# Optimization experiments

Hardware: AMD Instinct MI355X
Metric: run time of the kernel (lower is better)

The kernel has to match this reference:

```python
"""Two layers of a bidirectional hybrid encoder trunk with sandwich RMSNorm.

Layer 0 (even): one combined input projection feeds two parallel head groups:
  A = bidirectional HGRN2 gated linear recurrence with state expansion (4 heads, chunkwise),
  B = FNet Fourier mixing (real part of 2-D DFT over positions x channels, 4 channel groups).
  Their outputs are concatenated and mapped by one output projection.
Layer 1 (odd): C = windowed grouped-query attention (+-128 tokens) with ALiBi and per-head sink logits,
  evaluated in banded 128-query blocks.
Every layer: x += post_norm(mixer(pre_norm(x))); x += post_norm(swiglu(pre_norm(x))).

Input  x: (BATCH, SEQ, D_MODEL) float32.  Output: (BATCH, SEQ, D_MODEL).
"""
import jax, jax.numpy as jnp
from jax import lax

D_MODEL = 1024
BATCH = 8
SEQ = 2048
DEPTH = 2

EPS = 1e-6
N_EVEN = (DEPTH + 1) // 2
N_ODD = DEPTH // 2

A_HEADS = 4
A_KDIM = 128
A_VDIM = 128
A_FDIM = A_HEADS * A_KDIM
A_WIDTH = A_HEADS * A_VDIM
CHUNK = 32
B_GROUPS = 4
B_GDIM = 128
B_WIDTH = B_GROUPS * B_GDIM
AB_SPLITS = (A_FDIM, 2 * A_FDIM, 3 * A_FDIM, 3 * A_FDIM + A_WIDTH, 3 * A_FDIM + 2 * A_WIDTH)
AB_IN = 3 * A_FDIM + 2 * A_WIDTH + B_WIDTH
AB_OUT = A_WIDTH + B_WIDTH
C_HEADS = 16
C_KV = 4
C_GROUP = C_HEADS // C_KV
C_HDIM = 64
C_QKV = (C_HEADS + 2 * C_KV) * C_HDIM
WINDOW = 128
QBLOCK = 128
D_FF = -(-8 * D_MODEL // (3 * 256)) * 256


def _rmsnorm(x, gain):
    xf = x.astype(jnp.float32)
    y = xf * lax.rsqrt(jnp.mean(xf * xf, axis=-1, keepdims=True) + EPS)
    return (y * gain.astype(jnp.float32)).astype(x.dtype)


def _gla_chunkwise(q, k, v, logf):
    """S_t = diag(f_t) S_{t-1} + k_t v_t^T ; o_t = S_t^T q_t.
    q, k, logf: (B,H,T,K) float32 ; v: (B,H,T,V) float32 -> (B,H,T,V)."""
    b, h, t, dk = q.shape
    dv = v.shape[-1]
    n = t // CHUNK
    q, k, v, logf = (a.reshape(b, h, n, CHUNK, a.shape[-1]) for a in (q, k, v, logf))
    g = jnp.cumsum(logf, axis=3)
    g_ref = g[:, :, :, CHUNK // 2 - 1:CHUNK // 2, :]
    g_last = g[:, :, :, -1:, :]
    qr = q * jnp.exp(g - g_ref)
    kr = k * jnp.exp(g_ref - g)
    scores = jnp.einsum('bhnck,bhnsk->bhncs', qr, kr)
    causal_in_chunk = jnp.tril(jnp.ones((CHUNK, CHUNK), dtype=bool))
    scores = jnp.where(causal_in_chunk, scores, 0.0)
    o_intra = jnp.einsum('bhncs,bhnsv->bhncv', scores, v)
    q_in = q * jnp.exp(g)
    k_out = k * jnp.exp(g_last - g)
    decay = jnp.exp(g_last[:, :, :, 0, :])

    def step(state, xs):
        q_c, k_c, v_c, d_c = xs
        o_c = jnp.einsum('bhck,bhkv->bhcv', q_c, state)
        state = d_c[..., None] * state + jnp.einsum('bhck,bhcv->bhkv', k_c, v_c)
        return state, o_c

    xs = tuple(jnp.moveaxis(a, 2, 0) for a in (q_in, k_out, v, decay))
    s0 = jnp.zeros((b, h, dk, dv), jnp.float32)
    _, o_inter = lax.scan(step, s0, xs)
    o = o_intra + jnp.moveaxis(o_inter, 0, 2)
    return o.reshape(b, h, t, dv)


def _hgrn2_fourier_mixer(hn, w_in, lb, out_gain, w_out):
    """hn: (B,T,D) normalised input; lb: (2, A_FDIM) lower bounds (fwd, bwd)."""
    b, t, _ = hn.shape
    proj = hn @ w_in
    q, zf, zb, iv, gate, u = jnp.split(proj, AB_SPLITS, axis=-1)

    def heads(a, d):
        return a.reshape(b, t, A_HEADS, d).transpose(0, 2, 1, 3).astype(jnp.float32)

    qh = heads(q, A_KDIM) * (A_KDIM ** -0.5)
    vh = heads(iv, A_VDIM)

    def gates(z, lb_dir):
        lb_h = lb_dir.reshape(A_HEADS, 1, A_KDIM)
        f = lb_h + (1.0 - lb_h) * jax.nn.sigmoid(heads(z, A_KDIM))
        return 1.0 - f, jnp.log(f)

    k_f, lf_f = gates(zf, lb[0])
    k_b, lf_b = gates(zb, lb[1])
    o_fwd = _gla_chunkwise(qh, k_f, vh, lf_f)
    flip = lambda a: jnp.flip(a, axis=2)
    o_bwd = flip(_gla_chunkwise(flip(qh), flip(k_b), flip(vh), flip(lf_b)))
    o = o_fwd + o_bwd
    o = o * lax.rsqrt(jnp.mean(o * o, axis=-1, keepdims=True) + EPS) * out_gain.astype(jnp.float32)[:, None, :]
    o = o.transpose(0, 2, 1, 3).reshape(b, t, A_WIDTH).astype(hn.dtype) * jax.nn.silu(gate)
    ug = u.reshape(b, t, B_GROUPS, B_GDIM).astype(jnp.float32)
    fo = jnp.fft.fft2(ug, axes=(1, 3), norm='ortho').real.reshape(b, t, B_WIDTH).astype(hn.dtype)
    return jnp.concatenate([o, fo], axis=-1) @ w_out


def _window_attention_mixer(hn, w_qkv, sink, w_out):
    b, t, _ = hn.shape
    qkv = hn @ w_qkv
    q, k, v = jnp.split(qkv, (C_HEADS * C_HDIM, (C_HEADS + C_KV) * C_HDIM), axis=-1)
    q = q.reshape(b, t, C_KV, C_GROUP, C_HDIM)
    k = k.reshape(b, t, C_KV, C_HDIM)
    v = v.reshape(b, t, C_KV, C_HDIM)
    pad = ((0, 0), (WINDOW, WINDOW), (0, 0), (0, 0))
    kp = jnp.pad(k, pad)
    vp = jnp.pad(v, pad)
    nb = t // QBLOCK
    span = QBLOCK + 2 * WINDOW
    qb = jnp.moveaxis(q.reshape(b, nb, QBLOCK, C_KV, C_GROUP, C_HDIM), 1, 0)
    slopes = (2.0 ** (-8.0 * jnp.arange(1, C_HEADS + 1, dtype=jnp.float32) / C_HEADS)).reshape(C_KV, C_GROUP, 1, 1)
    sink_logit = sink.astype(jnp.float32).reshape(C_KV, C_GROUP, 1, 1)
    scale = C_HDIM ** -0.5

    def block(args):
        j, q_blk = args
        start = j * QBLOCK
        k_blk = lax.dynamic_slice_in_dim(kp, start, span, axis=1)
        v_blk = lax.dynamic_slice_in_dim(vp, start, span, axis=1)
        qpos = start + jnp.arange(QBLOCK)
        kpos = start - WINDOW + jnp.arange(span)
        dist = jnp.abs(qpos[:, None] - kpos[None, :])
        valid = (dist <= WINDOW) & (kpos >= 0)[None, :] & (kpos < t)[None, :]
        s = jnp.einsum('bqkgd,bskd->bkgqs', q_blk, k_blk).astype(jnp.float32) * scale
        s = jnp.where(valid, s - slopes * dist.astype(jnp.float32), -jnp.inf)
        s = jnp.concatenate([s, jnp.broadcast_to(sink_logit, s.shape[:-1] + (1,))], axis=-1)
        p = jax.nn.softmax(s, axis=-1)[..., :-1]
        return jnp.einsum('bkgqs,bskd->bqkgd', p.astype(v_blk.dtype), v_blk)

    o = lax.map(block, (jnp.arange(nb), qb))
    o = jnp.moveaxis(o, 0, 1).reshape(b, t, C_HEADS * C_HDIM)
    return o @ w_out


def _swiglu(hn, w1, w3, w2):
    return (jax.nn.silu(hn @ w1) * (hn @ w3)) @ w2


def setup_inputs(seed: int = 0) -> dict:
    key = jax.random.key(seed)
    ks = jax.random.split(key, 13)
    f32 = jnp.float32
    nrm = lambda k, shape, fan_in: jax.random.normal(k, shape, f32) * (fan_in ** -0.5)
    return {
        "x": jax.random.normal(ks[0], (BATCH, SEQ, D_MODEL), f32),
        "norm_gains": 1.0 + 0.05 * jax.random.normal(ks[1], (DEPTH, 4, D_MODEL), f32),
        "ab_w_in": nrm(ks[2], (N_EVEN, D_MODEL, AB_IN), D_MODEL),
        "ab_lb_table": 0.5 * jax.random.normal(ks[3], (N_EVEN + 1, 2, A_FDIM), f32),
        "ab_out_gain": 1.0 + 0.05 * jax.random.normal(ks[4], (N_EVEN, A_HEADS, A_VDIM), f32),
        "ab_w_out": nrm(ks[5], (N_EVEN, AB_OUT, D_MODEL), AB_OUT),
        "c_w_qkv": nrm(ks[6], (N_ODD, D_MODEL, C_QKV), D_MODEL),
        "c_sink": 0.5 * jax.random.normal(ks[7], (N_ODD, C_HEADS), f32),
        "c_w_out": nrm(ks[8], (N_ODD, C_HEADS * C_HDIM, D_MODEL), C_HEADS * C_HDIM),
        "ffn_w1": nrm(ks[9], (DEPTH, D_MODEL, D_FF), D_MODEL),
        "ffn_w3": nrm(ks[10], (DEPTH, D_MODEL, D_FF), D_MODEL),
        "ffn_w2": nrm(ks[11], (DEPTH, D_FF, D_MODEL), D_FF),
    }


def reference(x, norm_gains, ab_w_in, ab_lb_table, ab_out_gain, ab_w_out, c_w_qkv, c_sink, c_w_out, ffn_w1, ffn_w3, ffn_w2):
    lb_all = jnp.cumsum(jax.nn.softmax(ab_lb_table.astype(jnp.float32), axis=0), axis=0)
    for layer in range(DEPTH):
        gains = norm_gains[layer]
        hn = _rmsnorm(x, gains[0])
        if layer % 2 == 0:
            e = layer // 2
            m = _hgrn2_fourier_mixer(hn, ab_w_in[e], lb_all[e], ab_out_gain[e], ab_w_out[e])
        else:
            o = layer // 2
            m = _window_attention_mixer(hn, c_w_qkv[o], c_sink[o], c_w_out[o])
        x = x + _rmsnorm(m, gains[1])
        hn = _rmsnorm(x, gains[2])
        x = x + _rmsnorm(_swiglu(hn, ffn_w1[layer], ffn_w3[layer], ffn_w2[layer]), gains[3])
    return x
```

## Files before the change

kernel.hip:

```cpp
#include <hip/hip_runtime.h>
#include <hip/hip_cooperative_groups.h>
#include <cstdio>
#include <cstdint>
namespace cg = cooperative_groups;
namespace pg8 {
#define PG8_LAS __attribute__((address_space(3)))
typedef unsigned short bf16_t;
typedef short bf16x8 __attribute__((ext_vector_type(8)));
typedef float f32x4 __attribute__((ext_vector_type(4)));
typedef unsigned u32x4 __attribute__((ext_vector_type(4)));
constexpr int BM = 256, BK = 64, HALF = 128, HTB = HALF * BK * 2  , STAGE_BYTES = 8 * HTB, NXCD = 8, WGM = 8;

__host__ __device__ __forceinline__ int lds_byte(int r, int c) { const int st = (r >> 4) * 2 + (c >> 5), rr = r & 15, cc = c & 31, ob = rr * 64 + cc * 2; return st * 1024 + (ob ^ (((ob >> 9) & 1) << 5)); }
__host__ __device__ __forceinline__ void stage_rc(int b, int& R, int& C) { const int st = b / 1024, sb = b % 1024, swz = sb ^ (((sb >> 9) & 1) << 5); R = (st >> 1) * 16 + swz / 64; C = (st & 1) * 32 + (swz % 64) / 2; }
__host__ __device__ __forceinline__ int perm32(int rho) { const int n = rho >> 4, i = rho & 15; return 8 * (i >> 2) + 4 * n + (i & 3); }

struct Unit { int pm, pn; };
struct Gemm { const bf16_t* A; const bf16_t* Bt; int M, N, K; };

struct StaticOrder {
    int nM, nN, nwg, G, c;
    __host__ __device__ void init(int M, int N, int G_, int c_) { nM = M / BM; nN = N / BM; nwg = nM * nN; G = G_; c = c_; }
    __host__ __device__ bool next(int i, Unit& u) const {
        const long L = (long)i * G + c; if (L >= nwg) return false;
        int wgid = (int)L; { const int q = nwg / NXCD, r = nwg % NXCD, xcd = wgid % NXCD, off = wgid / NXCD; wgid = (xcd < r ? xcd * (q + 1) : r * (q + 1) + (xcd - r) * q) + off; }
        const int nig = WGM * nN, gid = wgid / nig, fm = gid * WGM, gsz = (nM - fm) < WGM ? (nM - fm) : WGM;
        u.pm = fm + ((wgid % nig) % gsz); u.pn = (wgid % nig) / gsz; return true;
    }
    __device__ __forceinline__ void a_ready(const Unit&) const {}
    __device__ __forceinline__ void done(const Unit&) const {}
};

typedef float f32x2_t __attribute__((ext_vector_type(2))); typedef __bf16 bf16x2_t __attribute__((ext_vector_type(2)));
__device__ __forceinline__ unsigned cvt_pk_bf16(float lo, float hi) { f32x2_t v = {lo, hi}; bf16x2_t b = __builtin_convertvector(v, bf16x2_t); return __builtin_bit_cast(unsigned, b); }
template <class Epi, class Sched, bool ALIGN_EPI = false, bool SP2 = false>
__device__ __forceinline__ void gemm_phase(PG8_LAS unsigned char* lds, const Gemm g, const Sched& S, const Epi& E) {
    const int tid = threadIdx.x, wid = __builtin_amdgcn_readfirstlane(tid >> 6), lane = tid & 63, wr = wid >> 2, wc = wid & 3, fr = lane & 15, fq = lane >> 4;
    const int K = g.K, nt = K / BK;
    unsigned voffA[2], voffB[2];
#pragma unroll
    for (int i = 0; i < 2; ++i) { int R, C; stage_rc(tid * 16 + i * 8192, R, C); const int Rb = Epi::PERM ? ((R & ~31) + perm32(R & 31)) : R;
        voffA[i] = (unsigned)(R * K + C) * 2u; voffB[i] = (unsigned)(Rb * K + C) * 2u; }
    const size_t kstep = (size_t)(BK * 2);
    const size_t hstep = (size_t)HALF * K * 2;
    const size_t tstep = 2 * hstep;
    const unsigned ldsw = (unsigned)wid * 1024u;
    const int aoff = lds_byte(wr * 64 + fr, fq * 8), boff = lds_byte(wc * 32 + fr, fq * 8);
#define PG8_SA(b, h) (((b) * 2 + (h)) * HTB)
#define PG8_SB(b, h) ((4 + (b) * 2 + (h)) * HTB)
#define PG8_STAGE(bufoff, gbase, voff) do { _Pragma("unroll") for (int _i = 0; _i < 2; ++_i) \
        __builtin_amdgcn_global_load_lds((const unsigned*)((const char*)(gbase) + (voff)[_i]), (PG8_LAS unsigned*)(lds + (bufoff) + ldsw + _i * 8192), 16, 0, 0); } while (0)
#define PG8_LDA(dst, b, h) do { _Pragma("unroll") for (int m = 0; m < 4; ++m) _Pragma("unroll") for (int k = 0; k < 2; ++k) dst[m][k] = *(const PG8_LAS bf16x8*)(lds + PG8_SA(b, h) + aoff + m * 2048 + k * 1024); } while (0)
#define PG8_LDB(dst, b, h) do { _Pragma("unroll") for (int n = 0; n < 2; ++n) _Pragma("unroll") for (int k = 0; k < 2; ++k) dst[n][k] = *(const PG8_LAS bf16x8*)(lds + PG8_SB(b, h) + boff + n * 2048 + k * 1024); } while (0)
#define PG8_MMA(ai, bj, At, Bt) do { __builtin_amdgcn_s_setprio(1); _Pragma("unroll") for (int m = 0; m < 4; ++m) _Pragma("unroll") for (int n = 0; n < 2; ++n) _Pragma("unroll") for (int k = 0; k < 2; ++k) \
        acc[ai][bj][m][n] = __builtin_amdgcn_mfma_f32_16x16x32_bf16(Bt[n][k], At[m][k], acc[ai][bj][m][n], 0, 0, 0); __builtin_amdgcn_s_setprio(0); } while (0)
#define PG8_WAIT_V(n) asm volatile("s_waitcnt vmcnt(" #n ")" ::: "memory")
#define PG8_WAIT_L(n) asm volatile("s_waitcnt lgkmcnt(" #n ")" ::: "memory")
#define PG8_BAR __builtin_amdgcn_s_barrier()
#define PG8_SCHED __builtin_amdgcn_sched_barrier(0)
    Unit cur, nxt; int ui = 0;
    if (!S.next(0, cur)) return;
    f32x4 acc[2][2][4][2];
#pragma unroll
    for (int a = 0; a < 2; ++a)
#pragma unroll
        for (int b = 0; b < 2; ++b)
#pragma unroll
            for (int m = 0; m < 4; ++m)
#pragma unroll
                for (int n = 0; n < 2; ++n) acc[a][b][m][n] = (f32x4){0.f, 0.f, 0.f, 0.f};
    bf16x8 At[4][2], B0[2][2], B1[2][2];
    const char* cA = (const char*)g.A + (size_t)cur.pm * tstep; const char* cB = (const char*)g.Bt + (size_t)cur.pn * tstep;
    S.a_ready(cur);
    if constexpr (SP2) {
        PG8_STAGE(PG8_SB(0, 0), cB, voffB); PG8_STAGE(PG8_SB(0, 1), cB + hstep, voffB); PG8_STAGE(PG8_SA(0, 0), cA, voffA); PG8_STAGE(PG8_SA(0, 1), cA + hstep, voffA);
        if (wr == 1) PG8_BAR;
        PG8_WAIT_V(2); PG8_BAR;
        PG8_STAGE(PG8_SB(1, 0), cB + kstep, voffB); PG8_STAGE(PG8_SA(1, 0), cA + kstep, voffA); PG8_STAGE(PG8_SB(1, 1), cB + hstep + kstep, voffB);
        PG8_WAIT_V(6); PG8_BAR;
    } else {
        PG8_STAGE(PG8_SB(0, 0), cB, voffB); PG8_STAGE(PG8_SA(0, 0), cA, voffA); PG8_STAGE(PG8_SB(0, 1), cB + hstep, voffB); PG8_STAGE(PG8_SA(0, 1), cA + hstep, voffA);
        if (wr == 1) PG8_BAR;
        PG8_WAIT_V(4); PG8_BAR;
        PG8_STAGE(PG8_SB(1, 0), cB + kstep, voffB); PG8_STAGE(PG8_SA(1, 0), cA + kstep, voffA); PG8_STAGE(PG8_SB(1, 1), cB + hstep + kstep, voffB);
        PG8_WAIT_V(6); PG8_BAR;
    }
    for (;;) {
        const bool has_next = S.next(ui + 1, nxt);
        const char* nA = has_next ? (const char*)g.A + (size_t)nxt.pm * tstep : cA; const char* nB = has_next ? (const char*)g.Bt + (size_t)nxt.pn * tstep : cB;
        for (int t = 0; t < nt; t += 2) {
            const bool last = (t == nt - 2);
            const char* a1 = cA + (size_t)(t + 1) * kstep;
            const char* a2 = last ? nA : cA + (size_t)(t + 2) * kstep; const char* b2 = last ? nB : cB + (size_t)(t + 2) * kstep;
            const char* a3 = a2 + kstep; const char* b3 = b2 + kstep;
            if (last && has_next) S.a_ready(nxt);
            if constexpr (SP2) {
            PG8_LDB(B0, 0, 0); PG8_LDB(B1, 0, 1); PG8_SCHED; PG8_LDA(At, 0, 0); PG8_STAGE(PG8_SA(1, 1), a1 + hstep, voffA);
            PG8_WAIT_V(8); PG8_WAIT_L(0); PG8_BAR; PG8_MMA(0, 0, At, B0); PG8_MMA(0, 1, At, B1); PG8_BAR; PG8_SCHED;
            PG8_LDA(At, 0, 1); PG8_STAGE(PG8_SB(0, 0), b2, voffB); PG8_STAGE(PG8_SB(0, 1), b2 + hstep, voffB); PG8_STAGE(PG8_SA(0, 0), a2, voffA);
            PG8_WAIT_V(8); PG8_WAIT_L(0); PG8_BAR; PG8_MMA(1, 0, At, B0); PG8_MMA(1, 1, At, B1); PG8_BAR; PG8_SCHED;
            PG8_LDB(B0, 1, 0); PG8_LDB(B1, 1, 1); PG8_SCHED; PG8_LDA(At, 1, 0); PG8_STAGE(PG8_SA(0, 1), a2 + hstep, voffA);
            PG8_WAIT_V(8); PG8_WAIT_L(0); PG8_BAR; PG8_MMA(0, 0, At, B0); PG8_MMA(0, 1, At, B1); PG8_BAR; PG8_SCHED;
            PG8_LDA(At, 1, 1); PG8_STAGE(PG8_SB(1, 0), b3, voffB); PG8_STAGE(PG8_SB(1, 1), b3 + hstep, voffB); PG8_STAGE(PG8_SA(1, 0), a3, voffA);
            PG8_WAIT_V(8); PG8_WAIT_L(0); PG8_BAR; PG8_MMA(1, 0, At, B0); PG8_MMA(1, 1, At, B1); PG8_BAR; PG8_SCHED;
            } else {
            PG8_LDB(B0, 0, 0); PG8_SCHED; PG8_LDA(At, 0, 0); PG8_STAGE(PG8_SA(1, 1), a1 + hstep, voffA);
            PG8_WAIT_L(8); PG8_BAR; PG8_WAIT_L(0); PG8_MMA(0, 0, At, B0); PG8_BAR; PG8_SCHED;
            PG8_LDB(B1, 0, 1); PG8_STAGE(PG8_SB(0, 0), b2, voffB);
            PG8_BAR; PG8_WAIT_L(0); PG8_MMA(0, 1, At, B1); PG8_BAR;
            PG8_LDA(At, 0, 1); PG8_STAGE(PG8_SA(0, 0), a2, voffA);
            PG8_BAR; PG8_WAIT_L(0); PG8_MMA(1, 0, At, B0); PG8_BAR; PG8_SCHED;
            PG8_STAGE(PG8_SB(0, 1), b2 + hstep, voffB);
            PG8_WAIT_V(6); PG8_BAR; PG8_MMA(1, 1, At, B1); PG8_BAR;
            PG8_LDB(B0, 1, 0); PG8_SCHED; PG8_LDA(At, 1, 0); PG8_STAGE(PG8_SA(0, 1), a2 + hstep, voffA);
            PG8_WAIT_L(8); PG8_BAR; PG8_WAIT_L(0); PG8_MMA(0, 0, At, B0); PG8_BAR; PG8_SCHED;
            PG8_LDB(B1, 1, 1); PG8_STAGE(PG8_SB(1, 0), b3, voffB);
            PG8_BAR; PG8_WAIT_L(0); PG8_MMA(0, 1, At, B1); PG8_BAR;
            PG8_LDA(At, 1, 1); PG8_STAGE(PG8_SA(1, 0), a3, voffA);
            PG8_BAR; PG8_WAIT_L(0); PG8_MMA(1, 0, At, B0); PG8_BAR; PG8_SCHED;
            PG8_STAGE(PG8_SB(1, 1), b3 + hstep, voffB);
            PG8_WAIT_V(6); PG8_BAR; PG8_MMA(1, 1, At, B1); PG8_BAR;
            }
        }
        if constexpr (ALIGN_EPI) { if (wr == 0) PG8_BAR; }
        if constexpr (!Epi::AFTER_DRAIN) { E(acc, cur, wr, wc, fr, fq); S.done(cur); }
        if (!has_next) break;
#pragma unroll
        for (int a = 0; a < 2; ++a)
#pragma unroll
            for (int b = 0; b < 2; ++b)
#pragma unroll
                for (int m = 0; m < 4; ++m)
#pragma unroll
                    for (int n = 0; n < 2; ++n) acc[a][b][m][n] = (f32x4){0.f, 0.f, 0.f, 0.f};
        cur = nxt; cA = nA; cB = nB; ++ui;
        if constexpr (ALIGN_EPI) { if (wr == 1) PG8_BAR; }
    }
    PG8_WAIT_V(0);
    if constexpr (!ALIGN_EPI) { if (wr == 0) PG8_BAR; }
    PG8_BAR;
    if constexpr (Epi::AFTER_DRAIN) { E.fused(acc, cur, wr, wc, fr, fq, lds, wid, lane); S.done(cur); }
#undef PG8_SA
#undef PG8_SB
#undef PG8_STAGE
#undef PG8_LDA
#undef PG8_LDB
#undef PG8_MMA
#undef PG8_WAIT_V
#undef PG8_WAIT_L
#undef PG8_BAR
#undef PG8_SCHED
}
}

#define LAS __attribute__((address_space(3)))
using pg8::bf16_t; using pg8::bf16x8; using pg8::f32x4; using pg8::u32x4; using pg8::Unit; using pg8::cvt_pk_bf16;
typedef float f32x16 __attribute__((ext_vector_type(16)));
typedef unsigned u32x2 __attribute__((ext_vector_type(2)));
typedef short s16x4 __attribute__((ext_vector_type(4)));
#define MFMA32(a, b, c) __builtin_amdgcn_mfma_f32_32x32x16_bf16((a), (b), (c), 0, 0, 0)

constexpr int NB = 8, T = 2048, D = 1024, M = NB * T, FF = 2816;
constexpr float EPS = 1e-6f;
constexpr float LOG2E = 1.4426950408889634f;
constexpr int LDS_BYTES = 147456;

constexpr size_t MiB = 1u << 20;
constexpr size_t WS_WP = 1 * MiB;
constexpr size_t WS_WCS = 6 * MiB;
constexpr size_t WS_DFT = 8 * MiB;
constexpr size_t WS_WO0 = 24 * MiB;
constexpr size_t WS_WQKV = 26 * MiB;
constexpr size_t WS_WO1 = 29 * MiB;
constexpr size_t WS_W13 = 31 * MiB;
constexpr size_t WS_W2 = 53 * MiB;
constexpr size_t W13_STRIDE = (size_t)5632 * 1024, W2_STRIDE = (size_t)1024 * 2816;
constexpr size_t WS_XN = 66 * MiB;
constexpr size_t WS_MBUF = 98 * MiB;
constexpr size_t WS_YT = 98 * MiB;
constexpr size_t WS_OFB = 130 * MiB;
constexpr size_t WS_Q0 = 162 * MiB;
constexpr size_t WS_V0 = 178 * MiB;
constexpr size_t WS_GATE = 194 * MiB;
constexpr size_t WS_ACAT = 210 * MiB;
constexpr size_t WS_H = 162 * MiB;
constexpr size_t WS_QKV1 = 162 * MiB;
constexpr size_t WS_END = 256 * MiB;

__device__ __forceinline__ unsigned f2bf(float f) { unsigned u = __builtin_bit_cast(unsigned, f); return (u + 0x7fffu + ((u >> 16) & 1u)) >> 16; }
__device__ __forceinline__ float bf2f(unsigned short h) { return __builtin_bit_cast(float, (unsigned)h << 16); }
__device__ __forceinline__ float wave_sum(float v) {
#pragma unroll
    for (int o = 1; o < 64; o <<= 1) v += __shfl_xor(v, o);
    return v;
}
__device__ __forceinline__ int crow(int r, int hi) { return (r & 3) + 8 * (r >> 2) + 4 * hi; }
#define LDS_WAIT() asm volatile("s_waitcnt lgkmcnt(0)" ::: "memory")
#define XB_TMO      128
#define XB_XCNT(j)  (256  + 64 * (j))
#define XB_XSUB(j)  (1280 + 64 * (j))
#define XB_XGEN(j)  (2304 + 64 * (j))
#define XB_TOP      3328
#define XB_TOPGEN   3392
#define XCD_BAR_WORDS 3456
#define XB_SPIN_CAP (1u << 18)

__device__ __forceinline__ unsigned xb_ld(unsigned* p)              { return __hip_atomic_load(p, __ATOMIC_RELAXED, __HIP_MEMORY_SCOPE_AGENT); }
__device__ __forceinline__ unsigned xb_add(unsigned* p, unsigned v) { return __hip_atomic_fetch_add(p, v, __ATOMIC_RELAXED, __HIP_MEMORY_SCOPE_AGENT); }
__device__ __forceinline__ unsigned xb_xcc_id() { return (unsigned)__builtin_amdgcn_s_getreg((3 << 11) | 20) & 0xFu; }
#define XB_SPIN(cond, bar) do { unsigned _sp = 0; while (cond) { __builtin_amdgcn_s_sleep(1); \
    if ((++_sp & 255u) == 0u) { if (xb_ld(&(bar)[XB_TMO])) break; if (_sp > XB_SPIN_CAP) { atomicAdd(&(bar)[XB_TMO], 1u); break; } } } } while (0)

struct XcdBarrier {
    unsigned* bar; unsigned x;
    volatile LAS unsigned* st;
};

__device__ __forceinline__ XcdBarrier xcd_barrier_post(unsigned* bar, volatile LAS unsigned* st) {
    XcdBarrier b; b.bar = bar; b.x = xb_xcc_id(); b.st = st;
    if (threadIdx.x == 0) (void)xb_add(&bar[XB_XCNT(b.x)], 1u);
    return b;
}
__device__ __forceinline__ void xcd_barrier_complete(unsigned* bar, unsigned x, unsigned& nloc, unsigned& nx) {
    const unsigned G = gridDim.x * gridDim.y * gridDim.z;
    unsigned sum, cnt, mine, sp = 0u;
    for (;;) {
        sum = 0u; cnt = 0u; mine = 0u;
#pragma unroll
        for (unsigned j = 0; j < 16; ++j) { const unsigned c = xb_ld(&bar[XB_XCNT(j)]); sum += c; cnt += (c > 0u) ? 1u : 0u; mine = (j == x) ? c : mine; }
        if (sum == G) break;
        __builtin_amdgcn_s_sleep(1);
        if ((++sp & 255u) == 0u) { if (xb_ld(&bar[XB_TMO])) break; if (sp > XB_SPIN_CAP) { atomicAdd(&bar[XB_TMO], 1u); break; } }
    }
    nloc = mine > 0u ? mine : 1u; nx = cnt > 0u ? cnt : 1u;
}

__device__ __forceinline__ void xcd_barrier(const XcdBarrier& b) {
    asm volatile("s_waitcnt vmcnt(0)" ::: "memory");
    __syncthreads();
    if (threadIdx.x == 0) {
        unsigned* bar = b.bar;
        __builtin_amdgcn_s_waitcnt(0);
        unsigned nloc = b.st[0], nx = b.st[1];
        if (nloc == 0u) { xcd_barrier_complete(bar, b.x, nloc, nx); b.st[0] = nloc; b.st[1] = nx; }
        const unsigned old = xb_add(&bar[XB_XSUB(b.x)], 1u);
        const unsigned gen = old / nloc;
        if (old + 1u == (gen + 1u) * nloc) {
            __builtin_amdgcn_fence(__ATOMIC_RELEASE, "agent");
            asm volatile("s_waitcnt vmcnt(0)" ::: "memory");
            const unsigned og = xb_add(&bar[XB_TOP], 1u);
            const unsigned tg = og / nx;
            if (og + 1u == (tg + 1u) * nx) xb_add(&bar[XB_TOPGEN], 1u);
            else XB_SPIN(xb_ld(&bar[XB_TOPGEN]) == tg, bar);
            __builtin_amdgcn_fence(__ATOMIC_ACQUIRE, "agent");
            xb_add(&bar[XB_XGEN(b.x)], 1u);
            asm volatile("s_waitcnt vmcnt(0)" ::: "memory");
        } else {
            XB_SPIN(xb_ld(&bar[XB_XGEN(b.x)]) == gen, bar);
            __builtin_amdgcn_fence(__ATOMIC_ACQUIRE, "agent");
            asm volatile("s_waitcnt vmcnt(0)" ::: "memory");
        }
    }
    __syncthreads();
}

struct EpiProj {
    static constexpr bool PERM = true, AFTER_DRAIN = false;
    bf16_t* Q0; float* LOGF; const float* tab;
    __device__ __forceinline__ void operator()(const f32x4 (&acc)[2][2][4][2], const Unit& u, int wr, int wc, int fr, int fq) const {
        const int seg = u.pn >> 1;
        const int cseg = (u.pn & 1) * 256 + wc * 32 + 8 * fq;
        const int row0 = u.pm * 256 + wr * 64 + fr;
        if (seg == 1 || seg == 2) {
            const int dir = seg - 1;
#pragma unroll
            for (int bj = 0; bj < 2; ++bj) {
                const int c = cseg + bj * 128;
                const f32x4 ta0 = *(const f32x4*)(tab + dir * 512 + c), ta1 = *(const f32x4*)(tab + dir * 512 + c + 4);
                const f32x4 tb0 = *(const f32x4*)(tab + 1024 + dir * 512 + c), tb1 = *(const f32x4*)(tab + 1024 + dir * 512 + c + 4);
                f32x4 lb0, lb1;
#pragma unroll
                for (int e = 0; e < 4; ++e) { lb0[e] = 1.0f / (1.0f + __expf(tb0[e] - ta0[e])); lb1[e] = 1.0f / (1.0f + __expf(tb1[e] - ta1[e])); }
#pragma unroll
                for (int ai = 0; ai < 2; ++ai)
#pragma unroll
                    for (int m = 0; m < 4; ++m) {
                        float* dst = LOGF + (size_t)(row0 + ai * 128 + m * 16) * 1024 + dir * 512 + c;
                        const f32x4 z0 = acc[ai][bj][m][0], z1 = acc[ai][bj][m][1]; f32x4 o0, o1;
#pragma unroll
                        for (int e = 0; e < 4; ++e) {
                            const float s0 = 1.0f / (1.0f + __expf(-z0[e])), s1 = 1.0f / (1.0f + __expf(-z1[e]));
                            o0[e] = __logf(lb0[e] + (1.0f - lb0[e]) * s0); o1[e] = __logf(lb1[e] + (1.0f - lb1[e]) * s1);
                        }
                        *(f32x4*)dst = o0; *(f32x4*)(dst + 4) = o1;
                    }
            }
        } else {
            bf16_t* base = Q0 + (size_t)(seg == 0 ? 0 : seg - 2) * ((size_t)M * 512);
            const float sc = seg == 0 ? 0.08838834764831845f : 1.0f;
#pragma unroll
            for (int bj = 0; bj < 2; ++bj) {
                const int c = cseg + bj * 128;
#pragma unroll
                for (int ai = 0; ai < 2; ++ai)
#pragma unroll
                    for (int m = 0; m < 4; ++m) {
                        f32x4 v0 = acc[ai][bj][m][0], v1 = acc[ai][bj][m][1];
                        if (seg == 4) {
#pragma unroll
                            for (int e = 0; e < 4; ++e) { v0[e] = v0[e] / (1.0f + __expf(-v0[e])); v1[e] = v1[e] / (1.0f + __expf(-v1[e])); }
                        } else { v0 = v0 * sc; v1 = v1 * sc; }
                        u32x4 w; w.x = cvt_pk_bf16(v0[0], v0[1]); w.y = cvt_pk_bf16(v0[2], v0[3]); w.z = cvt_pk_bf16(v1[0], v1[1]); w.w = cvt_pk_bf16(v1[2], v1[3]);
                        *(u32x4*)(base + (size_t)(row0 + ai * 128 + m * 16) * 512 + c) = w;
                    }
            }
        }
    }
};
struct EpiYt {
    static constexpr bool PERM = true, AFTER_DRAIN = false;
    bf16_t* Yt;
    __device__ __forceinline__ void operator()(const f32x4 (&acc)[2][2][4][2], const Unit& u, int wr, int wc, int fr, int fq) const {
        const int row0 = u.pm * 256 + wr * 64 + fr, tok0 = u.pn * 256 + wc * 32 + 8 * fq;
#pragma unroll
        for (int ai = 0; ai < 2; ++ai)
#pragma unroll
            for (int m = 0; m < 4; ++m) {
                const int f = row0 + ai * 128 + m * 16, cs = f >> 9, n_ = f & 511;
#pragma unroll
                for (int bj = 0; bj < 2; ++bj) {
                    const int tok = tok0 + bj * 128, b = tok >> 11, t = tok & 2047;
                    const f32x4 v0 = acc[ai][bj][m][0], v1 = acc[ai][bj][m][1];
                    u32x4 w; w.x = cvt_pk_bf16(v0[0], v0[1]); w.y = cvt_pk_bf16(v0[2], v0[3]); w.z = cvt_pk_bf16(v1[0], v1[1]); w.w = cvt_pk_bf16(v1[2], v1[3]);
                    *(u32x4*)(Yt + ((size_t)(b * 512 + n_) * 2 + cs) * 2048 + t) = w;
                }
            }
    }
};
struct EpiFnet {
    static constexpr bool PERM = true, AFTER_DRAIN = false;
    bf16_t* ACAT;
    __device__ __forceinline__ void operator()(const f32x4 (&acc)[2][2][4][2], const Unit& u, int wr, int wc, int fr, int fq) const {
        const int row0 = u.pm * 256 + wr * 64 + fr, col0 = u.pn * 256 + wc * 32 + 8 * fq;
#pragma unroll
        for (int ai = 0; ai < 2; ++ai)
#pragma unroll
            for (int m = 0; m < 4; ++m) {
                const int k1 = row0 + ai * 128 + m * 16;
#pragma unroll
                for (int bj = 0; bj < 2; ++bj) {
                    const int c = col0 + bj * 128, b = c >> 9, n_ = c & 511;
                    const f32x4 v0 = acc[ai][bj][m][0], v1 = acc[ai][bj][m][1];
                    u32x4 w; w.x = cvt_pk_bf16(v0[0], v0[1]); w.y = cvt_pk_bf16(v0[2], v0[3]); w.z = cvt_pk_bf16(v1[0], v1[1]); w.w = cvt_pk_bf16(v1[2], v1[3]);
                    *(u32x4*)(ACAT + (size_t)(b * 2048 + k1) * 1024 + 512 + n_) = w;
                }
            }
    }
};
struct EpiF32 {
    static constexpr bool PERM = false, AFTER_DRAIN = false;
    float* O; int ldc;
    __device__ __forceinline__ void operator()(const f32x4 (&acc)[2][2][4][2], const Unit& u, int wr, int wc, int fr, int fq) const {
        const int row0 = u.pm * 256 + wr * 64 + fr, col0 = u.pn * 256 + wc * 32 + 4 * fq;
#pragma unroll
        for (int ai = 0; ai < 2; ++ai)
#pragma unroll
            for (int m = 0; m < 4; ++m) {
                float* rowp = O + (size_t)(row0 + ai * 128 + m * 16) * ldc + col0;
#pragma unroll
                for (int bj = 0; bj < 2; ++bj)
#pragma unroll
                    for (int n = 0; n < 2; ++n) *(f32x4*)(rowp + bj * 128 + n * 16) = acc[ai][bj][m][n];
            }
    }
};
struct EpiSwiglu {
    static constexpr bool PERM = true, AFTER_DRAIN = false;
    bf16_t* H;
    __device__ __forceinline__ void operator()(const f32x4 (&acc)[2][2][4][2], const Unit& u, int wr, int wc, int fr, int fq) const {
        const int row0 = u.pm * 256 + wr * 64 + fr, col0 = u.pn * 128 + wc * 32 + 8 * fq;
#pragma unroll
        for (int ai = 0; ai < 2; ++ai)
#pragma unroll
            for (int m = 0; m < 4; ++m) {
                float h[8];
#pragma unroll
                for (int n = 0; n < 2; ++n)
#pragma unroll
                    for (int e = 0; e < 4; ++e) { const float a = acc[ai][0][m][n][e], b = acc[ai][1][m][n][e]; h[4 * n + e] = a / (1.0f + __expf(-a)) * b; }
                u32x4 w; w.x = cvt_pk_bf16(h[0], h[1]); w.y = cvt_pk_bf16(h[2], h[3]); w.z = cvt_pk_bf16(h[4], h[5]); w.w = cvt_pk_bf16(h[6], h[7]);
                *(u32x4*)(H + (size_t)(row0 + ai * 128 + m * 16) * FF + col0) = w;
            }
    }
};
struct EpiQKV {
    static constexpr bool PERM = true, AFTER_DRAIN = false;
    bf16_t* O;
    __device__ __forceinline__ void operator()(const f32x4 (&acc)[2][2][4][2], const Unit& u, int wr, int wc, int fr, int fq) const {
        const int row0 = u.pm * 256 + wr * 64 + fr, col0 = u.pn * 256 + wc * 32 + 8 * fq;
        const float sc = u.pn < 4 ? 0.125f * LOG2E : 1.0f;
#pragma unroll
        for (int ai = 0; ai < 2; ++ai)
#pragma unroll
            for (int m = 0; m < 4; ++m)
#pragma unroll
                for (int bj = 0; bj < 2; ++bj) {
                    const f32x4 v0 = acc[ai][bj][m][0] * sc, v1 = acc[ai][bj][m][1] * sc;
                    u32x4 w; w.x = cvt_pk_bf16(v0[0], v0[1]); w.y = cvt_pk_bf16(v0[2], v0[3]); w.z = cvt_pk_bf16(v1[0], v1[1]); w.w = cvt_pk_bf16(v1[2], v1[3]);
                    *(u32x4*)(O + (size_t)(row0 + ai * 128 + m * 16) * 1536 + col0 + bj * 128) = w;
                }
    }
};

__device__ __forceinline__ void transpose_item(const float* W, int ldw, int K, bf16_t* WT, int k0, int n0src, int dst_row0, LAS float* scr, int lane) {
#pragma unroll 8
    for (int i = 0; i < 32; ++i) { const int kk = 2 * i + (lane >> 5); scr[kk * 33 + (lane & 31)] = W[(size_t)(k0 + kk) * ldw + n0src + (lane & 31)]; }
    LDS_WAIT();
    const int c = lane & 7;
#pragma unroll
    for (int j = 0; j < 4; ++j) {
        const int n = (lane >> 3) + 8 * j; const LAS float* s = scr + (8 * c) * 33 + n;
        u32x4 o; o.x = cvt_pk_bf16(s[0 * 33], s[1 * 33]); o.y = cvt_pk_bf16(s[2 * 33], s[3 * 33]); o.z = cvt_pk_bf16(s[4 * 33], s[5 * 33]); o.w = cvt_pk_bf16(s[6 * 33], s[7 * 33]);
        *(u32x4*)(WT + (size_t)(dst_row0 + n) * K + k0 + 8 * c) = o;
    }
    LDS_WAIT();
}
__device__ __forceinline__ void rms_row_to_bf16(const float* xrow, const float* gain, bf16_t* orow, int lane) {
    f32x4 v[4]; float ss = 0.f;
#pragma unroll
    for (int j = 0; j < 4; ++j) { v[j] = ((const f32x4*)xrow)[lane + 64 * j]; ss += (v[j].x * v[j].x + v[j].y * v[j].y) + (v[j].z * v[j].z + v[j].w * v[j].w); }
    const float r = rsqrtf(wave_sum(ss) * (1.0f / D) + EPS);
#pragma unroll
    for (int j = 0; j < 4; ++j) {
        const f32x4 g = ((const f32x4*)gain)[lane + 64 * j]; const f32x4 o = v[j] * r * g;
        u32x2 w; w.x = cvt_pk_bf16(o.x, o.y); w.y = cvt_pk_bf16(o.z, o.w);
        ((u32x2*)orow)[lane + 64 * j] = w;
    }
}
__device__ __forceinline__ void postnorm_rows(const float* xin, float* xout, const float* mbuf, const float* g_post, const float* g_pre, bf16_t* XN, int gw, int ngw, int lane) {
    for (int row = gw; row < M; row += ngw) {
        const f32x4* mr = (const f32x4*)(mbuf + (size_t)row * D); const f32x4* xr = (const f32x4*)(xin + (size_t)row * D);
        f32x4 mv[4], xv[4]; float ss = 0.f;
#pragma unroll
        for (int j = 0; j < 4; ++j) { mv[j] = mr[lane + 64 * j]; xv[j] = xr[lane + 64 * j]; ss += (mv[j].x * mv[j].x + mv[j].y * mv[j].y) + (mv[j].z * mv[j].z + mv[j].w * mv[j].w); }
        const float r = rsqrtf(wave_sum(ss) * (1.0f / D) + EPS);
        float ss2 = 0.f;
#pragma unroll
        for (int j = 0; j < 4; ++j) {
            const f32x4 g = ((const f32x4*)g_post)[lane + 64 * j];
            xv[j] = xv[j] + mv[j] * r * g;
            ((f32x4*)(xout + (size_t)row * D))[lane + 64 * j] = xv[j];
            ss2 += (xv[j].x * xv[j].x + xv[j].y * xv[j].y) + (xv[j].z * xv[j].z + xv[j].w * xv[j].w);
        }
        if (g_pre) {
            const float r2 = rsqrtf(wave_sum(ss2) * (1.0f / D) + EPS);
#pragma unroll
            for (int j = 0; j < 4; ++j) {
                const f32x4 g = ((const f32x4*)g_pre)[lane + 64 * j]; const f32x4 o = xv[j] * r2 * g;
                u32x2 w; w.x = cvt_pk_bf16(o.x, o.y); w.y = cvt_pk_bf16(o.z, o.w);
                ((u32x2*)(XN + (size_t)row * D))[lane + 64 * j] = w;
            }
        }
    }
}

constexpr int HG_G = 0, HG_QR = 16384, HG_KR = HG_QR + 8704, HG_QIN = HG_KR + 8704, HG_KO = HG_QIN + 8704, HG_V = HG_KO + 8704, HG_STB = HG_V + 32 * 72 * 2, HG_END = HG_STB + 2 * 64 * 136 * 2;
static_assert(HG_END <= 131072, "hgrn lds");
__device__ __forceinline__ bf16x8 gather8(const LAS bf16_t* p, int stride) {
    unsigned a0 = p[0], a1 = p[stride], a2 = p[2 * stride], a3 = p[3 * stride], a4 = p[4 * stride], a5 = p[5 * stride], a6 = p[6 * stride], a7 = p[7 * stride];
    u32x4 w; w.x = a0 | (a1 << 16); w.y = a2 | (a3 << 16); w.z = a4 | (a5 << 16); w.w = a6 | (a7 << 16);
    return __builtin_bit_cast(bf16x8, w);
}
__device__ __forceinline__ bf16x8 gather8p(const LAS bf16_t* p, int stride) {
    unsigned a0 = p[0], a1 = p[stride], a2 = p[2 * stride], a3 = p[3 * stride], a4 = p[8 * stride], a5 = p[9 * stride], a6 = p[10 * stride], a7 = p[11 * stride];
    u32x4 w; w.x = a0 | (a1 << 16); w.y = a2 | (a3 << 16); w.z = a4 | (a5 << 16); w.w = a6 | (a7 << 16);
    return __builtin_bit_cast(bf16x8, w);
}
__device__ __forceinline__ bf16x8 pack8(const f32x16& p, int s) {
    u32x4 w;
    if (s == 0) { w.x = cvt_pk_bf16(p[0], p[1]); w.y = cvt_pk_bf16(p[2], p[3]); w.z = cvt_pk_bf16(p[4], p[5]); w.w = cvt_pk_bf16(p[6], p[7]); }
    else        { w.x = cvt_pk_bf16(p[8], p[9]); w.y = cvt_pk_bf16(p[10], p[11]); w.z = cvt_pk_bf16(p[12], p[13]); w.w = cvt_pk_bf16(p[14], p[15]); }
    return __builtin_bit_cast(bf16x8, w);
}

__device__ __forceinline__ void hgrn_unit(LAS unsigned char* lds, int unit, const bf16_t* Q0, const float* LOGF, const bf16_t* V0, bf16_t* OFB) {
    const int vs = unit & 1, dir = (unit >> 1) & 1, h = (unit >> 2) & 3, b = unit >> 4;
    const int tid = threadIdx.x, lane = tid & 63, wave = __builtin_amdgcn_readfirstlane(tid >> 6), l31 = lane & 31, hi = lane >> 5;
    LAS float* G = (LAS float*)(lds + HG_G);
    LAS bf16_t* QR = (LAS bf16_t*)(lds + HG_QR);
    LAS bf16_t* KR = (LAS bf16_t*)(lds + HG_KR);
    LAS bf16_t* QIN = (LAS bf16_t*)(lds + HG_QIN);
    LAS bf16_t* KO = (LAS bf16_t*)(lds + HG_KO);
    LAS bf16_t* VL = (LAS bf16_t*)(lds + HG_V);
    LAS bf16_t* STB = (LAS bf16_t*)(lds + HG_STB);
    const int r = tid >> 4, k0 = (tid & 15) * 8, v0 = (tid & 15) * 4;
    const int vt = wave >> 2, kt = wave & 3;
    for (int i = tid; i < 64 * 136 / 2; i += 512) ((LAS unsigned*)STB)[i] = 0u;
    f32x16 ST;
#pragma unroll
    for (int i = 0; i < 16; ++i) ST[i] = 0.f;
    const size_t tokb = (size_t)b * T;
    f32x4 nlf0, nlf1; u32x4 nq; u32x2 nv;
    {
        const int c = dir ? 63 : 0; const size_t tok = tokb + c * 32 + (dir ? 31 - r : r);
        const float* lp = LOGF + tok * 1024 + dir * 512 + h * 128 + k0; nlf0 = *(const f32x4*)lp; nlf1 = *(const f32x4*)(lp + 4);
        nq = *(const u32x4*)(Q0 + tok * 512 + h * 128 + k0);
        nv = *(const u32x2*)(V0 + tok * 512 + h * 128 + vs * 64 + v0);
    }
    int cur = 0;
    for (int ci = 0; ci < 64; ++ci) {
        const int c = dir ? 63 - ci : ci;
        const size_t base = tokb + (size_t)c * 32;
        float lf[8] = {nlf0.x, nlf0.y, nlf0.z, nlf0.w, nlf1.x, nlf1.y, nlf1.z, nlf1.w};
        const u32x4 qraw = nq;
        float kk[8];
#pragma unroll
        for (int j = 0; j < 8; ++j) kk[j] = 1.0f - __expf(lf[j]);
        *(LAS f32x4*)(G + r * 128 + k0) = nlf0; *(LAS f32x4*)(G + r * 128 + k0 + 4) = nlf1;
        *(LAS u32x2*)(VL + r * 72 + v0) = nv;
        if (ci + 1 < 64) {
            const int c2 = dir ? 62 - ci : ci + 1; const size_t tok = tokb + c2 * 32 + (dir ? 31 - r : r);
            const float* lp = LOGF + tok * 1024 + dir * 512 + h * 128 + k0; nlf0 = *(const f32x4*)lp; nlf1 = *(const f32x4*)(lp + 4);
            nq = *(const u32x4*)(Q0 + tok * 512 + h * 128 + k0);
            nv = *(const u32x2*)(V0 + tok * 512 + h * 128 + vs * 64 + v0);
        }
        __syncthreads();
        if (tid < 128) {
            float a = 0.f;
#pragma unroll
            for (int t = 0; t < 32; ++t) { a += G[t * 128 + tid]; G[t * 128 + tid] = a; }
        }
        __syncthreads();
        {
            float g[8], gr[8], gl[8];
            { const f32x4 a0 = *(LAS f32x4*)(G + r * 128 + k0), a1 = *(LAS f32x4*)(G + r * 128 + k0 + 4);
              const f32x4 b0 = *(LAS f32x4*)(G + 15 * 128 + k0), b1 = *(LAS f32x4*)(G + 15 * 128 + k0 + 4);
              const f32x4 c0 = *(LAS f32x4*)(G + 31 * 128 + k0), c1 = *(LAS f32x4*)(G + 31 * 128 + k0 + 4);
#pragma unroll
              for (int j = 0; j < 4; ++j) { g[j] = a0[j]; g[4 + j] = a1[j]; gr[j] = b0[j]; gr[4 + j] = b1[j]; gl[j] = c0[j]; gl[4 + j] = c1[j]; } }
            float q[8];
            q[0] = bf2f((unsigned short)(qraw.x & 0xffff)); q[1] = bf2f((unsigned short)(qraw.x >> 16));
            q[2] = bf2f((unsigned short)(qraw.y & 0xffff)); q[3] = bf2f((unsigned short)(qraw.y >> 16));
            q[4] = bf2f((unsigned short)(qraw.z & 0xffff)); q[5] = bf2f((unsigned short)(qraw.z >> 16));
            q[6] = bf2f((unsigned short)(qraw.w & 0xffff)); q[7] = bf2f((unsigned short)(qraw.w >> 16));
            float qr[8], kr[8], qi[8], ko[8];
#pragma unroll
            for (int j = 0; j < 8; ++j) {
                qr[j] = q[j] * __expf(g[j] - gr[j]); kr[j] = kk[j] * __expf(gr[j] - g[j]);
                qi[j] = q[j] * __expf(g[j]);         ko[j] = kk[j] * __expf(gl[j] - g[j]);
            }
            u32x4 w;
            w.x = cvt_pk_bf16(qr[0], qr[1]); w.y = cvt_pk_bf16(qr[2], qr[3]); w.z = cvt_pk_bf16(qr[4], qr[5]); w.w = cvt_pk_bf16(qr[6], qr[7]); *(LAS u32x4*)(QR + r * 136 + k0) = w;
            w.x = cvt_pk_bf16(kr[0], kr[1]); w.y = cvt_pk_bf16(kr[2], kr[3]); w.z = cvt_pk_bf16(kr[4], kr[5]); w.w = cvt_pk_bf16(kr[6], kr[7]); *(LAS u32x4*)(KR + r * 136 + k0) = w;
            w.x = cvt_pk_bf16(qi[0], qi[1]); w.y = cvt_pk_bf16(qi[2], qi[3]); w.z = cvt_pk_bf16(qi[4], qi[5]); w.w = cvt_pk_bf16(qi[6], qi[7]); *(LAS u32x4*)(QIN + r * 136 + k0) = w;
            w.x = cvt_pk_bf16(ko[0], ko[1]); w.y = cvt_pk_bf16(ko[2], ko[3]); w.z = cvt_pk_bf16(ko[4], ko[5]); w.w = cvt_pk_bf16(ko[6], ko[7]); *(LAS u32x4*)(KO + r * 136 + k0) = w;
        }
        __syncthreads();
        if (wave < 2) {
            const int ot = wave;
            f32x16 p;
#pragma unroll
            for (int i = 0; i < 16; ++i) p[i] = 0.f;
#pragma unroll
            for (int ks = 0; ks < 8; ++ks) {
                const bf16x8 a = *(const LAS bf16x8*)(KR + l31 * 136 + 16 * ks + 8 * hi);
                const bf16x8 bq = *(const LAS bf16x8*)(QR + l31 * 136 + 16 * ks + 8 * hi);
                p = MFMA32(a, bq, p);
            }
#pragma unroll
            for (int i = 0; i < 16; ++i) { if (crow(i, hi) > l31) p[i] = 0.f; }
            const bf16x8 pf0 = pack8(p, 0), pf1 = pack8(p, 1);
            f32x16 o;
#pragma unroll
            for (int i = 0; i < 16; ++i) o[i] = 0.f;
            { const bf16x8 a0 = gather8p(VL + (4 * hi) * 72 + ot * 32 + l31, 72); o = MFMA32(a0, pf0, o);
              const bf16x8 a1 = gather8p(VL + (16 + 4 * hi) * 72 + ot * 32 + l31, 72); o = MFMA32(a1, pf1, o); }
            const LAS bf16_t* stb = STB + cur * (64 * 136);
#pragma unroll
            for (int ks = 0; ks < 8; ++ks) {
                const bf16x8 a = *(const LAS bf16x8*)(stb + (ot * 32 + l31) * 136 + 16 * ks + 8 * hi);
                const bf16x8 bq = *(const LAS bf16x8*)(QIN + l31 * 136 + 16 * ks + 8 * hi);
                o = MFMA32(a, bq, o);
            }
            const size_t tok = base + (dir ? 31 - l31 : l31);
            bf16_t* op = OFB + ((size_t)dir * M + tok) * 512 + h * 128 + vs * 64 + ot * 32 + 4 * hi;
#pragma unroll
            for (int g4 = 0; g4 < 4; ++g4) { u32x2 w; w.x = cvt_pk_bf16(o[4 * g4], o[4 * g4 + 1]); w.y = cvt_pk_bf16(o[4 * g4 + 2], o[4 * g4 + 3]); *(u32x2*)(op + 8 * g4) = w; }
        }
        {
            const float dec = __expf(G[31 * 128 + kt * 32 + l31]);
#pragma unroll
            for (int i = 0; i < 16; ++i) ST[i] *= dec;
#pragma unroll
            for (int st = 0; st < 2; ++st) {
                const bf16x8 a = gather8(VL + (16 * st + 8 * hi) * 72 + vt * 32 + l31, 72);
                const bf16x8 bk = gather8(KO + (16 * st + 8 * hi) * 136 + kt * 32 + l31, 136);
                ST = MFMA32(a, bk, ST);
            }
            LAS bf16_t* stn = STB + (cur ^ 1) * (64 * 136);
#pragma unroll
            for (int i = 0; i < 16; ++i) stn[(vt * 32 + crow(i, hi)) * 136 + kt * 32 + l31] = (bf16_t)f2bf(ST[i]);
        }
        __syncthreads();
        cur ^= 1;
    }
}

constexpr int AT_K = 0, AT_V = 384 * 72 * 2, AT_END = 2 * 384 * 72 * 2;
static_assert(AT_END <= 131072, "attn lds");
__device__ __forceinline__ void attn_unit(LAS unsigned char* lds, int unit, const bf16_t* QKV, const float* sink, bf16_t* OUT) {
    const int qb = unit & 15, kv = (unit >> 4) & 3, b = unit >> 6;
    const int tid = threadIdx.x, lane = tid & 63, wave = __builtin_amdgcn_readfirstlane(tid >> 6), l31 = lane & 31, hi = lane >> 5;
    LAS bf16_t* KL = (LAS bf16_t*)(lds + AT_K);
    LAS bf16_t* VL = (LAS bf16_t*)(lds + AT_V);
    const int Q0p = qb * 128, kbase = Q0p - 128;
    const size_t tokb = (size_t)b * T;
#pragma unroll
    for (int it = 0; it < 6; ++it) {
        const int idx = tid + it * 512, row = idx >> 3, c8 = idx & 7, pos = kbase + row;
        u32x4 kx = {0u, 0u, 0u, 0u}, vx = {0u, 0u, 0u, 0u};
        if (pos >= 0 && pos < T) {
            const bf16_t* p = QKV + (tokb + pos) * 1536 + kv * 64 + c8 * 8;
            kx = *(const u32x4*)(p + 1024); vx = *(const u32x4*)(p + 1280);
        }
        *(LAS u32x4*)(KL + row * 72 + c8 * 8) = kx; *(LAS u32x4*)(VL + row * 72 + c8 * 8) = vx;
    }
    __syncthreads();
    const int g = wave >> 1, hh = kv * 4 + g, half = wave & 1;
    const float slope2 = exp2f(-0.5f * (float)(hh + 1)) * LOG2E, sink2 = sink[hh] * LOG2E;
    for (int qt = 0; qt < 2; ++qt) {
        const int q0l = half * 64 + qt * 32, qpos = Q0p + q0l + l31;
        bf16x8 qf[4];
        { const bf16_t* qp = QKV + (tokb + qpos) * 1536 + hh * 64 + 8 * hi;
#pragma unroll
          for (int s = 0; s < 4; ++s) qf[s] = *(const bf16x8*)(qp + 16 * s); }
        float mrun = sink2, lsum = hi == 0 ? 1.0f : 0.0f;
        f32x16 o0, o1;
#pragma unroll
        for (int i = 0; i < 16; ++i) { o0[i] = 0.f; o1[i] = 0.f; }
        for (int kt = 0; kt < 9; ++kt) {
            const int krow0 = q0l + 32 * kt, kpos0 = kbase + krow0;
            if (kpos0 + 31 < 0 || kpos0 >= T) continue;
            f32x16 s;
#pragma unroll
            for (int i = 0; i < 16; ++i) s[i] = 0.f;
#pragma unroll
            for (int ks = 0; ks < 4; ++ks) {
                const bf16x8 a = *(const LAS bf16x8*)(KL + (krow0 + l31) * 72 + 16 * ks + 8 * hi);
                s = MFMA32(a, qf[ks], s);
            }
            float tmax = -INFINITY;
#pragma unroll
            for (int i = 0; i < 16; ++i) {
                const int kpos = kpos0 + crow(i, hi); const int dist = qpos > kpos ? qpos - kpos : kpos - qpos;
                const bool valid = dist <= 128 && kpos >= 0 && kpos < T;
                const float sv = valid ? s[i] - slope2 * (float)dist : -INFINITY;
                s[i] = sv; tmax = fmaxf(tmax, sv);
            }
            tmax = fmaxf(tmax, __shfl_xor(tmax, 32));
            const float mnew = fmaxf(mrun, tmax), alpha = exp2f(mrun - mnew);
            mrun = mnew; lsum *= alpha;
#pragma unroll
            for (int i = 0; i < 16; ++i) { o0[i] *= alpha; o1[i] *= alpha; }
            float ps = 0.f;
#pragma unroll
            for (int i = 0; i < 16; ++i) { const float pe = exp2f(s[i] - mnew); s[i] = pe; ps += pe; }
            lsum += ps;
            const bf16x8 pf0 = pack8(s, 0), pf1 = pack8(s, 1);
            { const bf16x8 a = gather8p(VL + (krow0 + 4 * hi) * 72 + l31, 72); o0 = MFMA32(a, pf0, o0); }
            { const bf16x8 a = gather8p(VL + (krow0 + 4 * hi) * 72 + 32 + l31, 72); o1 = MFMA32(a, pf0, o1); }
            { const bf16x8 a = gather8p(VL + (krow0 + 16 + 4 * hi) * 72 + l31, 72); o0 = MFMA32(a, pf1, o0); }
            { const bf16x8 a = gather8p(VL + (krow0 + 16 + 4 * hi) * 72 + 32 + l31, 72); o1 = MFMA32(a, pf1, o1); }
        }
        const float ltot = lsum + __shfl_xor(lsum, 32), inv = 1.0f / ltot;
        bf16_t* op = OUT + (tokb + qpos) * 1024 + hh * 64 + 4 * hi;
#pragma unroll
        for (int g4 = 0; g4 < 4; ++g4) {
            u32x2 w; w.x = cvt_pk_bf16(o0[4 * g4] * inv, o0[4 * g4 + 1] * inv); w.y = cvt_pk_bf16(o0[4 * g4 + 2] * inv, o0[4 * g4 + 3] * inv); *(u32x2*)(op + 8 * g4) = w;
            u32x2 w2; w2.x = cvt_pk_bf16(o1[4 * g4] * inv, o1[4 * g4 + 1] * inv); w2.y = cvt_pk_bf16(o1[4 * g4 + 2] * inv, o1[4 * g4 + 3] * inv); *(u32x2*)(op + 32 + 8 * g4) = w2;
        }
    }
    __syncthreads();
}

struct Args { const float* in[12]; float* out; unsigned char* ws; };

__device__ __forceinline__ void prologue(const Args& a, LAS unsigned char* lds, int gw, int ngw, int wave, int lane) {
    unsigned char* ws = a.ws;
    LAS float* scr = (LAS float*)(lds + wave * 16384);
    const float* w_in = a.in[2];
    constexpr int I_WCS = 256, I_DFT = 2048, I_T1 = 16 * 80, I_T2 = 16 * 32, I_T3 = 16 * 48, I_T4 = 16 * 32, I_T5 = 2 * 16 * 88, I_T6 = I_T5, I_T7 = 2 * 44 * 32;
    constexpr int NITEMS = I_WCS + I_DFT + I_T1 + I_T2 + I_T3 + I_T4 + I_T5 + I_T6 + I_T7;
    for (int it0 = gw; it0 < NITEMS; it0 += ngw) {
        int it = it0;
        if (it < I_WCS) {
            const int g = it >> 6, k0 = (it & 63) * 16;
#pragma unroll 4
            for (int i = 0; i < 32; ++i) { const int idx = i * 64 + lane, kk = idx >> 7, c = idx & 127; scr[kk * 128 + c] = w_in[(size_t)(k0 + kk) * 3072 + 2560 + g * 128 + c]; }
            LDS_WAIT();
            bf16_t* Wcs = (bf16_t*)(ws + WS_WCS);
            for (int pass = 0; pass < 2; ++pass) {
                const int k2 = lane + 64 * pass;
                float ac[16], as[16];
#pragma unroll
                for (int kk = 0; kk < 16; ++kk) { ac[kk] = 0.f; as[kk] = 0.f; }
                for (int c = 0; c < 128; ++c) {
                    const float ph = (float)((k2 * c) & 127) * (1.0f / 128.0f);
                    const float cc = __builtin_amdgcn_cosf(ph), sn = __builtin_amdgcn_sinf(ph);
#pragma unroll
                    for (int kk = 0; kk < 16; ++kk) { const float w = scr[kk * 128 + c]; ac[kk] += w * cc; as[kk] += w * sn; }
                }
                u32x4 o0, o1;
                o0.x = cvt_pk_bf16(ac[0], ac[1]); o0.y = cvt_pk_bf16(ac[2], ac[3]); o0.z = cvt_pk_bf16(ac[4], ac[5]); o0.w = cvt_pk_bf16(ac[6], ac[7]);
                o1.x = cvt_pk_bf16(ac[8], ac[9]); o1.y = cvt_pk_bf16(ac[10], ac[11]); o1.z = cvt_pk_bf16(ac[12], ac[13]); o1.w = cvt_pk_bf16(ac[14], ac[15]);
                bf16_t* d0 = Wcs + (size_t)(g * 128 + k2) * 1024 + k0; *(u32x4*)d0 = o0; *(u32x4*)(d0 + 8) = o1;
                o0.x = cvt_pk_bf16(as[0], as[1]); o0.y = cvt_pk_bf16(as[2], as[3]); o0.z = cvt_pk_bf16(as[4], as[5]); o0.w = cvt_pk_bf16(as[6], as[7]);
                o1.x = cvt_pk_bf16(as[8], as[9]); o1.y = cvt_pk_bf16(as[10], as[11]); o1.z = cvt_pk_bf16(as[12], as[13]); o1.w = cvt_pk_bf16(as[14], as[15]);
                bf16_t* d1 = Wcs + (size_t)(512 + g * 128 + k2) * 1024 + k0; *(u32x4*)d1 = o0; *(u32x4*)(d1 + 8) = o1;
            }
            LDS_WAIT();
            continue;
        }
        it -= I_WCS;
        if (it < I_DFT) {
            const int k1 = it; bf16_t* dr = (bf16_t*)(ws + WS_DFT) + (size_t)k1 * 4096;
#pragma unroll 2
            for (int i = 0; i < 8; ++i) {
                const int col0 = (i * 64 + lane) * 8, cs = col0 >> 11;
                float v[8];
#pragma unroll
                for (int j = 0; j < 8; ++j) {
                    const int t = (col0 + j) & 2047; const float ph = (float)((k1 * t) & 2047) * (1.0f / 2048.0f);
                    v[j] = (cs ? -__builtin_amdgcn_sinf(ph) : __builtin_amdgcn_cosf(ph)) * (1.0f / 512.0f);
                }
                u32x4 o; o.x = cvt_pk_bf16(v[0], v[1]); o.y = cvt_pk_bf16(v[2], v[3]); o.z = cvt_pk_bf16(v[4], v[5]); o.w = cvt_pk_bf16(v[6], v[7]);
                *(u32x4*)(dr + col0) = o;
            }
            continue;
        }
        it -= I_DFT;
        if (it < I_T1) { const int kb = it / 80, nb = it % 80; transpose_item(w_in, 3072, 1024, (bf16_t*)(ws + WS_WP), kb * 64, nb * 32, nb * 32, scr, lane); continue; }
        it -= I_T1;
        if (it < I_T2) { const int kb = it / 32, nb = it % 32; transpose_item(a.in[5], 1024, 1024, (bf16_t*)(ws + WS_WO0), kb * 64, nb * 32, nb * 32, scr, lane); continue; }
        it -= I_T2;
        if (it < I_T3) { const int kb = it / 48, nb = it % 48; transpose_item(a.in[6], 1536, 1024, (bf16_t*)(ws + WS_WQKV), kb * 64, nb * 32, nb * 32, scr, lane); continue; }
        it -= I_T3;
        if (it < I_T4) { const int kb = it / 32, nb = it % 32; transpose_item(a.in[8], 1024, 1024, (bf16_t*)(ws + WS_WO1), kb * 64, nb * 32, nb * 32, scr, lane); continue; }
        it -= I_T4;
        if (it < I_T5 + I_T6) {
            const int which = it >= I_T5; if (which) it -= I_T5;
            const int layer = it / (16 * 88); it -= layer * (16 * 88);
            const int kb = it / 88, nb = it % 88, n0 = nb * 32;
            const float* src = (which ? a.in[10] : a.in[9]) + (size_t)layer * 1024 * FF;
            transpose_item(src, FF, 1024, (bf16_t*)(ws + WS_W13) + (size_t)layer * W13_STRIDE, kb * 64, n0, 256 * (n0 >> 7) + 128 * which + (n0 & 127), scr, lane); continue;
        }
        it -= I_T5 + I_T6;
        { const int layer = it / (44 * 32); it -= layer * (44 * 32);
          const int kb = it / 32, nb = it % 32;
          transpose_item(a.in[11] + (size_t)layer * FF * 1024, 1024, FF, (bf16_t*)(ws + WS_W2) + (size_t)layer * W2_STRIDE, kb * 64, nb * 32, nb * 32, scr, lane); }
    }
    for (int row = gw; row < M; row += ngw) rms_row_to_bf16(a.in[0] + (size_t)row * D, a.in[1], (bf16_t*)(ws + WS_XN) + (size_t)row * D, lane);
}

#ifndef PHMASK
#define PHMASK 0xffff
#endif
#ifndef REP_HGRN
#define REP_HGRN 1
#endif
#ifndef REP_SYNC
#define REP_SYNC 1
#endif
#ifndef REP_PRO
#define REP_PRO 1
#endif
#ifndef REP_ATTN
#define REP_ATTN 1
#endif
#ifndef REP_FNET
#define REP_FNET 1
#endif
#define GSYNC() do { for (int r_ = 0; r_ < REP_SYNC; ++r_) xcd_barrier(xbar); } while (0)

__global__ void __launch_bounds__(512, 2) fwd_megakernel(Args a) {
    extern __shared__ __attribute__((aligned(16))) unsigned char lds_raw[];
    LAS unsigned char* lds = (LAS unsigned char*)lds_raw;
    cg::grid_group grid = cg::this_grid();
    const int tid = threadIdx.x, lane = tid & 63, wave = __builtin_amdgcn_readfirstlane(tid >> 6);
    const int G = gridDim.x, bid = blockIdx.x, gw = bid * 8 + wave, ngw = G * 8;
    unsigned char* ws = a.ws;
    bf16_t* XN = (bf16_t*)(ws + WS_XN); float* MBUF = (float*)(ws + WS_MBUF);
    bf16_t* ACAT = (bf16_t*)(ws + WS_ACAT); bf16_t* HB = (bf16_t*)(ws + WS_H);
    float* LOGF = a.out;
    const float* gains = a.in[1];
    if (tid < 64) ((LAS unsigned*)(lds + 131072))[tid] = 0u;
    __syncthreads();
    XcdBarrier xbar = xcd_barrier_post((unsigned*)ws, (volatile LAS unsigned*)(lds + 131072 + 32));

#if PHMASK & 1
    for (int rp = 0; rp < REP_PRO; ++rp) prologue(a, lds, gw, ngw, wave, lane);
#endif
    grid.sync();

#if PHMASK & 2
    {
        pg8::Gemm g{XN, (const bf16_t*)(ws + WS_WP), M, 2560, 1024}; pg8::StaticOrder S; S.init(M, 2560, G, bid);
        EpiProj E{(bf16_t*)(ws + WS_Q0), LOGF, a.in[3]};
        static_assert(WS_V0 == WS_Q0 + (size_t)M * 512 * 2 && WS_GATE == WS_V0 + (size_t)M * 512 * 2, "Q0 | V0 | GATE consecutive");
        pg8::gemm_phase<EpiProj, pg8::StaticOrder, true, true>(lds, g, S, E);
    }
#endif
#if PHMASK & 4
    {
        pg8::Gemm g{(const bf16_t*)(ws + WS_WCS), XN, 1024, M, 1024}; pg8::StaticOrder S; S.init(1024, M, G, bid);
        EpiYt E{(bf16_t*)(ws + WS_YT)};
        pg8::gemm_phase<EpiYt, pg8::StaticOrder, true, true>(lds, g, S, E);
    }
#endif
    GSYNC();

    {
        const bool split = (G % 16) == 0;
        const bool do_f = !split || (((bid >> 3) & 1) == 0), do_h = !split || (((bid >> 3) & 1) == 1);
        const int gsz = split ? G / 2 : G, gidx = split ? (bid >> 4) * 8 + (bid & 7) : bid;
#if PHMASK & 8
        if (do_f) for (int rp = 0; rp < REP_FNET; ++rp) {
            pg8::Gemm g{(const bf16_t*)(ws + WS_DFT), (const bf16_t*)(ws + WS_YT), 2048, 4096, 4096}; pg8::StaticOrder S; S.init(2048, 4096, gsz, gidx);
            EpiFnet E{ACAT};
            pg8::gemm_phase<EpiFnet, pg8::StaticOrder, true, true>(lds, g, S, E);
        }
#endif
#if PHMASK & 16
        if (do_h) {
            for (int rp = 0; rp < REP_HGRN; ++rp) for (int u = gidx; u < 128; u += gsz) hgrn_unit(lds, u, (const bf16_t*)(ws + WS_Q0), LOGF, (const bf16_t*)(ws + WS_V0), (bf16_t*)(ws + WS_OFB));
        }
#endif
    }
    GSYNC();

    {
        const bf16_t* OFB = (const bf16_t*)(ws + WS_OFB); const bf16_t* GATE = (const bf16_t*)(ws + WS_GATE); const float* og = a.in[4];
        for (int row = gw; row < M; row += ngw) {
            const u32x4 f = *(const u32x4*)(OFB + (size_t)row * 512 + lane * 8), bw = *(const u32x4*)(OFB + ((size_t)M + row) * 512 + lane * 8), gt = *(const u32x4*)(GATE + (size_t)row * 512 + lane * 8);
            float o[8]; float ss = 0.f;
#pragma unroll
            for (int j = 0; j < 4; ++j) {
                o[2 * j] = bf2f((unsigned short)(f[j] & 0xffff)) + bf2f((unsigned short)(bw[j] & 0xffff));
                o[2 * j + 1] = bf2f((unsigned short)(f[j] >> 16)) + bf2f((unsigned short)(bw[j] >> 16));
                ss += o[2 * j] * o[2 * j] + o[2 * j + 1] * o[2 * j + 1];
            }
            ss += __shfl_xor(ss, 1); ss += __shfl_xor(ss, 2); ss += __shfl_xor(ss, 4); ss += __shfl_xor(ss, 8);
            const float r = rsqrtf(ss * (1.0f / 128.0f) + EPS);
            const f32x4 g0 = *(const f32x4*)(og + lane * 8), g1 = *(const f32x4*)(og + lane * 8 + 4);
            float res[8];
#pragma unroll
            for (int j = 0; j < 4; ++j) {
                res[2 * j] = o[2 * j] * r * (2 * j < 4 ? g0[2 * j] : g1[2 * j - 4]) * bf2f((unsigned short)(gt[j] & 0xffff));
                res[2 * j + 1] = o[2 * j + 1] * r * (2 * j + 1 < 4 ? g0[2 * j + 1] : g1[2 * j + 1 - 4]) * bf2f((unsigned short)(gt[j] >> 16));
            }
            u32x4 w; w.x = cvt_pk_bf16(res[0], res[1]); w.y = cvt_pk_bf16(res[2], res[3]); w.z = cvt_pk_bf16(res[4], res[5]); w.w = cvt_pk_bf16(res[6], res[7]);
            *(u32x4*)(ACAT + (size_t)row * 1024 + lane * 8) = w;
        }
    }
    GSYNC();

#pragma unroll
    for (int layer = 0; layer < 2; ++layer) {
        const float* gl = gains + (size_t)layer * 4 * D;
        if (layer == 1) {
            {
                pg8::Gemm g{XN, (const bf16_t*)(ws + WS_WQKV), M, 1536, 1024}; pg8::StaticOrder S; S.init(M, 1536, G, bid);
                EpiQKV E{(bf16_t*)(ws + WS_QKV1)};
                pg8::gemm_phase<EpiQKV, pg8::StaticOrder, true, true>(lds, g, S, E);
            }
            GSYNC();
#if PHMASK & 32
            for (int rp = 0; rp < REP_ATTN; ++rp) for (int u = bid; u < 512; u += G) attn_unit(lds, u, (const bf16_t*)(ws + WS_QKV1), a.in[7], ACAT);
#endif
            GSYNC();
        }
        {
            pg8::Gemm g{ACAT, (const bf16_t*)(ws + (layer == 0 ? WS_WO0 : WS_WO1)), M, 1024, 1024}; pg8::StaticOrder S; S.init(M, 1024, G, bid);
            EpiF32 E{MBUF, 1024};
            pg8::gemm_phase<EpiF32, pg8::StaticOrder, true, true>(lds, g, S, E);
        }
        GSYNC();
        postnorm_rows(layer == 0 ? a.in[0] : a.out, a.out, MBUF, gl + D, gl + 2 * D, XN, gw, ngw, lane);
        GSYNC();
        {
            pg8::Gemm g{XN, (const bf16_t*)(ws + WS_W13) + (size_t)layer * W13_STRIDE, M, 5632, 1024}; pg8::StaticOrder S; S.init(M, 5632, G, bid);
            EpiSwiglu E{HB};
            pg8::gemm_phase<EpiSwiglu, pg8::StaticOrder, true, true>(lds, g, S, E);
        }
        GSYNC();
        {
            pg8::Gemm g{HB, (const bf16_t*)(ws + WS_W2) + (size_t)layer * W2_STRIDE, M, 1024, FF}; pg8::StaticOrder S; S.init(M, 1024, G, bid);
            EpiF32 E{MBUF, 1024};
            pg8::gemm_phase<EpiF32, pg8::StaticOrder, true, true>(lds, g, S, E);
        }
        GSYNC();
        postnorm_rows(a.out, a.out, MBUF, gl + 3 * D, layer == 0 ? gains + 4 * D : nullptr, XN, gw, ngw, lane);
        if (layer == 0) GSYNC();
    }
}

extern "C" void kernel_launch(void* const* d_in, const int* in_sizes, int n_in, void* d_out, int out_size, void* d_ws, size_t ws_size, hipStream_t stream) {
    static int grid = 0;
    if (grid == 0) {
        if (n_in != 12 || out_size != M * D || ws_size < WS_END) { fprintf(stderr, "kernel_launch: unexpected shapes (n_in %d out %d ws %zu)\n", n_in, out_size, ws_size); grid = -1; return; }
        int dev = 0, cus = 0, per_cu = 0;
        hipGetDevice(&dev); hipDeviceGetAttribute(&cus, hipDeviceAttributeMultiprocessorCount, dev);
        if (hipFuncSetAttribute((const void*)fwd_megakernel, hipFuncAttributeMaxDynamicSharedMemorySize, LDS_BYTES) != hipSuccess) { fprintf(stderr, "kernel_launch: hipFuncSetAttribute failed\n"); grid = -1; return; }
        if (hipOccupancyMaxActiveBlocksPerMultiprocessor(&per_cu, (const void*)fwd_megakernel, 512, LDS_BYTES) != hipSuccess || per_cu < 1) { fprintf(stderr, "kernel_launch: occupancy query gave %d\n", per_cu); per_cu = 1; }
        (void)hipGetLastError();
        grid = cus;
    }
    if (grid < 0) return;
    Args a{};
    for (int i = 0; i < 12; ++i) a.in[i] = (const float*)d_in[i];
    a.out = (float*)d_out; a.ws = (unsigned char*)d_ws;
    if (hipMemsetAsync(d_ws, 0, 16384, stream) != hipSuccess) { fprintf(stderr, "kernel_launch: memset failed\n"); return; }
    void* args[] = {&a};
    hipError_t e = hipLaunchCooperativeKernel((const void*)fwd_megakernel, dim3(grid), dim3(512), args, LDS_BYTES, stream);
    if (e != hipSuccess) fprintf(stderr, "cooperative launch failed: %s (grid %d)\n", hipGetErrorString(e), grid);
}
```

Before: 1.380 ms.

## Fuse residual+RMSNorm into GEMM epilogues; use transposed LDS reads and cheaper ALiBi

Replaces the separate f32 output GEMM store and postnorm_rows pass with an epilogue that reduces row sums of squares across the four N-tiles through global atomics and per-row-block counters. It then applies the post-norm, the residual add and the next pre-norm in place, which removes two grid syncs and an f32 round trip per block. It also swaps gather-based V/K fragment loads for ds_read_tr16 transposed LDS reads, computes the ALiBi bias incrementally with masking only on edge tiles, vectorises the weight transpose loads, and restructures the DFT weight precompute onto two waves. The fused epilogue spin-waits on counters, so correctness depends on all tiles of a row block being co-resident and on a larger workspace memset.

Result: faster. 1.273 ms (-7.8%).

```diff
diff --git a/kernel.hip b/kernel.hip
--- a/kernel.hip
+++ b/kernel.hip
@@ -35,7 +35,8 @@
 __device__ __forceinline__ unsigned cvt_pk_bf16(float lo, float hi) { f32x2_t v = {lo, hi}; bf16x2_t b = __builtin_convertvector(v, bf16x2_t); return __builtin_bit_cast(unsigned, b); }
 template <class Epi, class Sched, bool ALIGN_EPI = false, bool SP2 = false>
 __device__ __forceinline__ void gemm_phase(PG8_LAS unsigned char* lds, const Gemm g, const Sched& S, const Epi& E) {
-    const int tid = threadIdx.x, wid = __builtin_amdgcn_readfirstlane(tid >> 6), lane = tid & 63, wr = wid >> 2, wc = wid & 3, fr = lane & 15, fq = lane >> 4;
+    int tid_ = threadIdx.x; asm volatile("" : "+v"(tid_));
+    const int tid = tid_, wid = __builtin_amdgcn_readfirstlane(tid >> 6), lane = tid & 63, wr = wid >> 2, wc = wid & 3, fr = lane & 15, fq = lane >> 4;
     const int K = g.K, nt = K / BK;
     unsigned voffA[2], voffB[2];
 #pragma unroll
@@ -175,6 +176,8 @@
 constexpr size_t WS_W13 = 31 * MiB;
 constexpr size_t WS_W2 = 53 * MiB;
 constexpr size_t W13_STRIDE = (size_t)5632 * 1024, W2_STRIDE = (size_t)1024 * 2816;
+constexpr size_t WS_CNT = 65536;
+constexpr size_t WS_XBUF = 64 * MiB;
 constexpr size_t WS_XN = 66 * MiB;
 constexpr size_t WS_MBUF = 98 * MiB;
 constexpr size_t WS_YT = 98 * MiB;
@@ -374,6 +377,94 @@
             }
     }
 };
+struct RowSsq {
+    unsigned* xbuf;
+    unsigned* cnt;
+    __device__ __forceinline__ void run(const f32x4 (&v)[2][2][4][2], const Unit& u, int wr, int wc, int fr, int fq, LAS unsigned char* lds, int wid, int lane) const {
+        LAS float* P = (LAS float*)lds;
+        LAS float* S = (LAS float*)(lds + 8192);
+#pragma unroll
+        for (int ai = 0; ai < 2; ++ai)
+#pragma unroll
+            for (int m = 0; m < 4; ++m) {
+                float q = 0.f;
+#pragma unroll
+                for (int bj = 0; bj < 2; ++bj)
+#pragma unroll
+                    for (int n = 0; n < 2; ++n) { const f32x4 x = v[ai][bj][m][n]; q += (x[0] * x[0] + x[1] * x[1]) + (x[2] * x[2] + x[3] * x[3]); }
+                q += __shfl_xor(q, 16); q += __shfl_xor(q, 32);
+                if (fq == 0) P[(ai * 128 + wr * 64 + m * 16 + fr) * 4 + wc] = q;
+            }
+        asm volatile("s_waitcnt lgkmcnt(0)" ::: "memory"); __builtin_amdgcn_s_barrier(); asm volatile("" ::: "memory");
+        const int row = wid * 32 + (lane & 31);
+        if (lane < 32) {
+            const float tot = (P[row * 4 + 0] + P[row * 4 + 1]) + (P[row * 4 + 2] + P[row * 4 + 3]);
+            __hip_atomic_store(xbuf + ((size_t)(u.pm * 256 + row) * 4 + u.pn), __float_as_uint(tot), __ATOMIC_RELAXED, __HIP_MEMORY_SCOPE_AGENT);
+        }
+        asm volatile("s_waitcnt vmcnt(0)" ::: "memory");
+        if (lane == 0) __hip_atomic_fetch_add(cnt + 64 * u.pm, 1u, __ATOMIC_RELAXED, __HIP_MEMORY_SCOPE_AGENT);
+        if (wid == 0) {
+            unsigned sp = 0;
+            while ((unsigned)__builtin_amdgcn_readfirstlane(__hip_atomic_load(cnt + 64 * u.pm, __ATOMIC_RELAXED, __HIP_MEMORY_SCOPE_AGENT)) < 32u) { __builtin_amdgcn_s_sleep(2); if (++sp > (1u << 22)) break; }
+            __builtin_amdgcn_fence(__ATOMIC_ACQUIRE, "agent");
+        }
+        asm volatile("s_waitcnt vmcnt(0) lgkmcnt(0)" ::: "memory"); __builtin_amdgcn_s_barrier(); asm volatile("" ::: "memory");
+        if (lane < 32) {
+            const unsigned* slot = xbuf + (size_t)(u.pm * 256 + row) * 4; float t = 0.f;
+#pragma unroll
+            for (int k = 0; k < 4; ++k) t += __uint_as_float(__hip_atomic_load(slot + k, __ATOMIC_RELAXED, __HIP_MEMORY_SCOPE_AGENT));
+            S[row] = t;
+        }
+        asm volatile("s_waitcnt lgkmcnt(0)" ::: "memory"); __builtin_amdgcn_s_barrier(); asm volatile("" ::: "memory");
+    }
+};
+template <int BANK, int GPOST, int GPRE> struct EpiRmsRes {
+    static constexpr bool PERM = false, AFTER_DRAIN = true, HAS_PRE = GPRE >= 0; static constexpr int bank = BANK;
+    const float* base; float* out; unsigned char* ws; const float* gains;
+    __device__ __forceinline__ void fused(f32x4 (&acc)[2][2][4][2], const Unit& u, int wr, int wc, int fr, int fq, LAS unsigned char* lds, int wid, int lane) const {
+        const LAS float* S = (const LAS float*)(lds + 8192);
+        const int col0 = u.pn * 256 + wc * 32 + 4 * fq;
+        const float* g_post = gains + GPOST; const float* g_pre = gains + (GPRE >= 0 ? GPRE : 0);
+        { const RowSsq st1{(unsigned*)(ws + WS_XBUF) + (size_t)bank * 65536, (unsigned*)(ws + WS_CNT) + bank * 4096}; st1.run(acc, u, wr, wc, fr, fq, lds, wid, lane); }
+#pragma unroll
+        for (int ai = 0; ai < 2; ++ai)
+#pragma unroll
+            for (int m = 0; m < 4; ++m) {
+                const int r = ai * 128 + wr * 64 + m * 16 + fr; const float rstd = rsqrtf(S[r] * (1.0f / 1024.0f) + EPS);
+                const size_t off = (size_t)(u.pm * 256 + r) * 1024 + col0;
+#pragma unroll
+                for (int bj = 0; bj < 2; ++bj)
+#pragma unroll
+                    for (int n = 0; n < 2; ++n) {
+                        const f32x4 g = *(const f32x4*)(g_post + col0 + bj * 128 + n * 16); const f32x4 bs = *(const f32x4*)(base + off + bj * 128 + n * 16);
+                        const f32x4 x1 = bs + acc[ai][bj][m][n] * rstd * g;
+                        acc[ai][bj][m][n] = x1; *(f32x4*)(out + off + bj * 128 + n * 16) = x1;
+                    }
+                asm volatile("" : "+v"(acc[ai][0][m][0]), "+v"(acc[ai][0][m][1]), "+v"(acc[ai][1][m][0]), "+v"(acc[ai][1][m][1]));
+                if (m & 1) asm volatile("" ::: "memory");
+            }
+        if constexpr (HAS_PRE) {
+            { const RowSsq st2{(unsigned*)(ws + WS_XBUF) + (size_t)(bank + 1) * 65536, (unsigned*)(ws + WS_CNT) + (bank + 1) * 4096}; st2.run(acc, u, wr, wc, fr, fq, lds, wid, lane); }
+            bf16_t* xn = (bf16_t*)(ws + WS_XN);
+#pragma unroll
+            for (int ai = 0; ai < 2; ++ai)
+#pragma unroll
+                for (int m = 0; m < 4; ++m) {
+                    const int r = ai * 128 + wr * 64 + m * 16 + fr; const float rstd = rsqrtf(S[r] * (1.0f / 1024.0f) + EPS);
+                    const size_t off = (size_t)(u.pm * 256 + r) * 1024 + col0;
+#pragma unroll
+                    for (int bj = 0; bj < 2; ++bj)
+#pragma unroll
+                        for (int n = 0; n < 2; ++n) {
+                            const f32x4 g = *(const f32x4*)(g_pre + col0 + bj * 128 + n * 16); const f32x4 o = acc[ai][bj][m][n] * rstd * g;
+                            u32x2 w; w.x = cvt_pk_bf16(o[0], o[1]); w.y = cvt_pk_bf16(o[2], o[3]);
+                            *(u32x2*)(xn + off + bj * 128 + n * 16) = w;
+                        }
+                    asm volatile("" ::: "memory");
+                }
+        }
+    }
+};
 struct EpiSwiglu {
     static constexpr bool PERM = true, AFTER_DRAIN = false;
     bf16_t* H;
@@ -413,8 +504,12 @@
 };
 
 __device__ __forceinline__ void transpose_item(const float* W, int ldw, int K, bf16_t* WT, int k0, int n0src, int dst_row0, LAS float* scr, int lane) {
-#pragma unroll 8
-    for (int i = 0; i < 32; ++i) { const int kk = 2 * i + (lane >> 5); scr[kk * 33 + (lane & 31)] = W[(size_t)(k0 + kk) * ldw + n0src + (lane & 31)]; }
+#pragma unroll
+    for (int i = 0; i < 8; ++i) {
+        const int kk = i * 8 + (lane >> 3), q4 = lane & 7;
+        const f32x4 v = *(const f32x4*)(W + (size_t)(k0 + kk) * ldw + n0src + 4 * q4);
+        LAS float* d = scr + kk * 33 + 4 * q4; d[0] = v.x; d[1] = v.y; d[2] = v.z; d[3] = v.w;
+    }
     LDS_WAIT();
     const int c = lane & 7;
 #pragma unroll
@@ -476,6 +571,9 @@
     u32x4 w; w.x = a0 | (a1 << 16); w.y = a2 | (a3 << 16); w.z = a4 | (a5 << 16); w.w = a6 | (a7 << 16);
     return __builtin_bit_cast(bf16x8, w);
 }
+typedef short v4i16_t __attribute__((ext_vector_type(4)));
+__device__ __forceinline__ s16x4 vtr(const LAS bf16_t* p) { return __builtin_bit_cast(s16x4, __builtin_amdgcn_ds_read_tr16_b64_v4i16((LAS v4i16_t*)p)); }
+__device__ __forceinline__ bf16x8 cat8(s16x4 lo, s16x4 hi) { return (bf16x8){lo[0], lo[1], lo[2], lo[3], hi[0], hi[1], hi[2], hi[3]}; }
 __device__ __forceinline__ bf16x8 pack8(const f32x16& p, int s) {
     u32x4 w;
     if (s == 0) { w.x = cvt_pk_bf16(p[0], p[1]); w.y = cvt_pk_bf16(p[2], p[3]); w.z = cvt_pk_bf16(p[4], p[5]); w.w = cvt_pk_bf16(p[6], p[7]); }
@@ -485,7 +583,7 @@
 
 __device__ __forceinline__ void hgrn_unit(LAS unsigned char* lds, int unit, const bf16_t* Q0, const float* LOGF, const bf16_t* V0, bf16_t* OFB) {
     const int vs = unit & 1, dir = (unit >> 1) & 1, h = (unit >> 2) & 3, b = unit >> 4;
-    const int tid = threadIdx.x, lane = tid & 63, wave = __builtin_amdgcn_readfirstlane(tid >> 6), l31 = lane & 31, hi = lane >> 5;
+    int tid_ = threadIdx.x; asm volatile("" : "+v"(tid_)); const int tid = tid_, lane = tid & 63, wave = __builtin_amdgcn_readfirstlane(tid >> 6), l31 = lane & 31, hi = lane >> 5;
     LAS float* G = (LAS float*)(lds + HG_G);
     LAS bf16_t* QR = (LAS bf16_t*)(lds + HG_QR);
     LAS bf16_t* KR = (LAS bf16_t*)(lds + HG_KR);
@@ -573,8 +671,9 @@
             f32x16 o;
 #pragma unroll
             for (int i = 0; i < 16; ++i) o[i] = 0.f;
-            { const bf16x8 a0 = gather8p(VL + (4 * hi) * 72 + ot * 32 + l31, 72); o = MFMA32(a0, pf0, o);
-              const bf16x8 a1 = gather8p(VL + (16 + 4 * hi) * 72 + ot * 32 + l31, 72); o = MFMA32(a1, pf1, o); }
+            { const LAS bf16_t* vp = VL + (4 * hi + ((lane & 15) >> 2)) * 72 + 16 * ((lane >> 4) & 1) + 4 * (lane & 3) + ot * 32;
+              const bf16x8 a0 = cat8(vtr(vp), vtr(vp + 8 * 72)); o = MFMA32(a0, pf0, o);
+              const bf16x8 a1 = cat8(vtr(vp + 16 * 72), vtr(vp + 24 * 72)); o = MFMA32(a1, pf1, o); }
             const LAS bf16_t* stb = STB + cur * (64 * 136);
 #pragma unroll
             for (int ks = 0; ks < 8; ++ks) {
@@ -593,8 +692,10 @@
             for (int i = 0; i < 16; ++i) ST[i] *= dec;
 #pragma unroll
             for (int st = 0; st < 2; ++st) {
-                const bf16x8 a = gather8(VL + (16 * st + 8 * hi) * 72 + vt * 32 + l31, 72);
-                const bf16x8 bk = gather8(KO + (16 * st + 8 * hi) * 136 + kt * 32 + l31, 136);
+                const LAS bf16_t* vp = VL + (16 * st + 8 * hi + ((lane & 15) >> 2)) * 72 + 16 * ((lane >> 4) & 1) + 4 * (lane & 3) + vt * 32;
+                const LAS bf16_t* kp = KO + (16 * st + 8 * hi + ((lane & 15) >> 2)) * 136 + 16 * ((lane >> 4) & 1) + 4 * (lane & 3) + kt * 32;
+                const bf16x8 a = cat8(vtr(vp), vtr(vp + 4 * 72));
+                const bf16x8 bk = cat8(vtr(kp), vtr(kp + 4 * 136));
                 ST = MFMA32(a, bk, ST);
             }
             LAS bf16_t* stn = STB + (cur ^ 1) * (64 * 136);
@@ -610,7 +711,7 @@
 static_assert(AT_END <= 131072, "attn lds");
 __device__ __forceinline__ void attn_unit(LAS unsigned char* lds, int unit, const bf16_t* QKV, const float* sink, bf16_t* OUT) {
     const int qb = unit & 15, kv = (unit >> 4) & 3, b = unit >> 6;
-    const int tid = threadIdx.x, lane = tid & 63, wave = __builtin_amdgcn_readfirstlane(tid >> 6), l31 = lane & 31, hi = lane >> 5;
+    int tid_ = threadIdx.x; asm volatile("" : "+v"(tid_)); const int tid = tid_, lane = tid & 63, wave = __builtin_amdgcn_readfirstlane(tid >> 6), l31 = lane & 31, hi = lane >> 5;
     LAS bf16_t* KL = (LAS bf16_t*)(lds + AT_K);
     LAS bf16_t* VL = (LAS bf16_t*)(lds + AT_V);
     const int Q0p = qb * 128, kbase = Q0p - 128;
@@ -628,6 +729,7 @@
     __syncthreads();
     const int g = wave >> 1, hh = kv * 4 + g, half = wave & 1;
     const float slope2 = exp2f(-0.5f * (float)(hh + 1)) * LOG2E, sink2 = sink[hh] * LOG2E;
+    const LAS bf16_t* vtr0 = VL + (4 * hi + ((lane & 15) >> 2)) * 72 + 16 * ((lane >> 4) & 1) + 4 * (lane & 3);
     for (int qt = 0; qt < 2; ++qt) {
         const int q0l = half * 64 + qt * 32, qpos = Q0p + q0l + l31;
         bf16x8 qf[4];
@@ -649,28 +751,42 @@
                 const bf16x8 a = *(const LAS bf16x8*)(KL + (krow0 + l31) * 72 + 16 * ks + 8 * hi);
                 s = MFMA32(a, qf[ks], s);
             }
-            float tmax = -INFINITY;
-#pragma unroll
-            for (int i = 0; i < 16; ++i) {
-                const int kpos = kpos0 + crow(i, hi); const int dist = qpos > kpos ? qpos - kpos : kpos - qpos;
-                const bool valid = dist <= 128 && kpos >= 0 && kpos < T;
-                const float sv = valid ? s[i] - slope2 * (float)dist : -INFINITY;
-                s[i] = sv; tmax = fmaxf(tmax, sv);
-            }
+            if (kt == 4) {
+#pragma unroll
+                for (int i = 0; i < 16; ++i) { const int dd = qpos - (kpos0 + crow(i, hi)); s[i] = __builtin_fmaf(-slope2, (float)(dd < 0 ? -dd : dd), s[i]); }
+            } else {
+                const float sg = kt < 4 ? 1.0f : -1.0f;
+                const int dq = qpos - kpos0 - 4 * hi;
+                const float base = -slope2 * sg * (float)dq, step = slope2 * sg;
+#pragma unroll
+                for (int i = 0; i < 16; ++i) s[i] = __builtin_fmaf(step, (float)((i & 3) + 8 * (i >> 2)), s[i] + base);
+                if (kt == 0) {
+#pragma unroll
+                    for (int i = 0; i < 16; ++i) { if (dq - ((i & 3) + 8 * (i >> 2)) > 128) s[i] = -INFINITY; }
+                }
+                if (kt == 8) {
+#pragma unroll
+                    for (int i = 0; i < 16; ++i) { if (((i & 3) + 8 * (i >> 2)) - dq > 128) s[i] = -INFINITY; }
+                }
+            }
+            float tmax = s[0];
+#pragma unroll
+            for (int i = 1; i < 16; ++i) tmax = fmaxf(tmax, s[i]);
             tmax = fmaxf(tmax, __shfl_xor(tmax, 32));
-            const float mnew = fmaxf(mrun, tmax), alpha = exp2f(mrun - mnew);
+            const float mnew = fmaxf(mrun, tmax), alpha = __builtin_amdgcn_exp2f(mrun - mnew);
             mrun = mnew; lsum *= alpha;
 #pragma unroll
             for (int i = 0; i < 16; ++i) { o0[i] *= alpha; o1[i] *= alpha; }
             float ps = 0.f;
 #pragma unroll
-            for (int i = 0; i < 16; ++i) { const float pe = exp2f(s[i] - mnew); s[i] = pe; ps += pe; }
+            for (int i = 0; i < 16; ++i) { const float pe = __builtin_amdgcn_exp2f(s[i] - mnew); s[i] = pe; ps += pe; }
             lsum += ps;
             const bf16x8 pf0 = pack8(s, 0), pf1 = pack8(s, 1);
-            { const bf16x8 a = gather8p(VL + (krow0 + 4 * hi) * 72 + l31, 72); o0 = MFMA32(a, pf0, o0); }
-            { const bf16x8 a = gather8p(VL + (krow0 + 4 * hi) * 72 + 32 + l31, 72); o1 = MFMA32(a, pf0, o1); }
-            { const bf16x8 a = gather8p(VL + (krow0 + 16 + 4 * hi) * 72 + l31, 72); o0 = MFMA32(a, pf1, o0); }
-            { const bf16x8 a = gather8p(VL + (krow0 + 16 + 4 * hi) * 72 + 32 + l31, 72); o1 = MFMA32(a, pf1, o1); }
+            const LAS bf16_t* vp = vtr0 + krow0 * 72;
+            { const bf16x8 a = cat8(vtr(vp), vtr(vp + 8 * 72)); o0 = MFMA32(a, pf0, o0); }
+            { const bf16x8 a = cat8(vtr(vp + 32), vtr(vp + 8 * 72 + 32)); o1 = MFMA32(a, pf0, o1); }
+            { const bf16x8 a = cat8(vtr(vp + 16 * 72), vtr(vp + 24 * 72)); o0 = MFMA32(a, pf1, o0); }
+            { const bf16x8 a = cat8(vtr(vp + 16 * 72 + 32), vtr(vp + 24 * 72 + 32)); o1 = MFMA32(a, pf1, o1); }
         }
         const float ltot = lsum + __shfl_xor(lsum, 32), inv = 1.0f / ltot;
         bf16_t* op = OUT + (tokb + qpos) * 1024 + hh * 64 + 4 * hi;
@@ -689,39 +805,36 @@
     unsigned char* ws = a.ws;
     LAS float* scr = (LAS float*)(lds + wave * 16384);
     const float* w_in = a.in[2];
-    constexpr int I_WCS = 256, I_DFT = 2048, I_T1 = 16 * 80, I_T2 = 16 * 32, I_T3 = 16 * 48, I_T4 = 16 * 32, I_T5 = 2 * 16 * 88, I_T6 = I_T5, I_T7 = 2 * 44 * 32;
-    constexpr int NITEMS = I_WCS + I_DFT + I_T1 + I_T2 + I_T3 + I_T4 + I_T5 + I_T6 + I_T7;
+    constexpr int I_DFT = 2048, I_T1 = 16 * 80, I_T2 = 16 * 32, I_T3 = 16 * 48, I_T4 = 16 * 32, I_T5 = 2 * 16 * 88, I_T6 = I_T5, I_T7 = 2 * 44 * 32;
+    constexpr int NITEMS = I_DFT + I_T1 + I_T2 + I_T3 + I_T4 + I_T5 + I_T6 + I_T7;
+    if (wave < 2) {
+        const int G_ = ngw >> 3, bid_ = gw >> 3;
+        bf16_t* Wcs = (bf16_t*)(ws + WS_WCS);
+        for (int j = wave * G_ + bid_; j < 512; j += 2 * G_) {
+            const int g = j >> 7, k0 = (j & 127) * 8;
+#pragma unroll
+            for (int i = 0; i < 4; ++i) { const int idx = i * 64 + lane, kk = idx >> 5, c4 = idx & 31; *(LAS f32x4*)(scr + kk * 128 + 4 * c4) = *(const f32x4*)(w_in + (size_t)(k0 + kk) * 3072 + 2560 + g * 128 + 4 * c4); }
+            LDS_WAIT();
+            float aca[8], asa[8], acb[8], asb[8];
+#pragma unroll
+            for (int kk = 0; kk < 8; ++kk) { aca[kk] = 0.f; asa[kk] = 0.f; acb[kk] = 0.f; asb[kk] = 0.f; }
+            for (int c = 0; c < 128; ++c) {
+                const float ph = (float)((lane * c) & 127) * (1.0f / 128.0f);
+                const float ca = __builtin_amdgcn_cosf(ph), sa = __builtin_amdgcn_sinf(ph);
+                const float cb = (c & 1) ? -ca : ca, sb = (c & 1) ? -sa : sa;
+#pragma unroll
+                for (int kk = 0; kk < 8; ++kk) { const float w = scr[kk * 128 + c]; aca[kk] += w * ca; asa[kk] += w * sa; acb[kk] += w * cb; asb[kk] += w * sb; }
+            }
+            u32x4 o;
+            o.x = cvt_pk_bf16(aca[0], aca[1]); o.y = cvt_pk_bf16(aca[2], aca[3]); o.z = cvt_pk_bf16(aca[4], aca[5]); o.w = cvt_pk_bf16(aca[6], aca[7]); *(u32x4*)(Wcs + (size_t)(g * 128 + lane) * 1024 + k0) = o;
+            o.x = cvt_pk_bf16(acb[0], acb[1]); o.y = cvt_pk_bf16(acb[2], acb[3]); o.z = cvt_pk_bf16(acb[4], acb[5]); o.w = cvt_pk_bf16(acb[6], acb[7]); *(u32x4*)(Wcs + (size_t)(g * 128 + lane + 64) * 1024 + k0) = o;
+            o.x = cvt_pk_bf16(asa[0], asa[1]); o.y = cvt_pk_bf16(asa[2], asa[3]); o.z = cvt_pk_bf16(asa[4], asa[5]); o.w = cvt_pk_bf16(asa[6], asa[7]); *(u32x4*)(Wcs + (size_t)(512 + g * 128 + lane) * 1024 + k0) = o;
+            o.x = cvt_pk_bf16(asb[0], asb[1]); o.y = cvt_pk_bf16(asb[2], asb[3]); o.z = cvt_pk_bf16(asb[4], asb[5]); o.w = cvt_pk_bf16(asb[6], asb[7]); *(u32x4*)(Wcs + (size_t)(512 + g * 128 + lane + 64) * 1024 + k0) = o;
+            LDS_WAIT();
+        }
+    }
     for (int it0 = gw; it0 < NITEMS; it0 += ngw) {
         int it = it0;
-        if (it < I_WCS) {
-            const int g = it >> 6, k0 = (it & 63) * 16;
-#pragma unroll 4
-            for (int i = 0; i < 32; ++i) { const int idx = i * 64 + lane, kk = idx >> 7, c = idx & 127; scr[kk * 128 + c] = w_in[(size_t)(k0 + kk) * 3072 + 2560 + g * 128 + c]; }
-            LDS_WAIT();
-            bf16_t* Wcs = (bf16_t*)(ws + WS_WCS);
-            for (int pass = 0; pass < 2; ++pass) {
-                const int k2 = lane + 64 * pass;
-                float ac[16], as[16];
-#pragma unroll
-                for (int kk = 0; kk < 16; ++kk) { ac[kk] = 0.f; as[kk] = 0.f; }
-                for (int c = 0; c < 128; ++c) {
-                    const float ph = (float)((k2 * c) & 127) * (1.0f / 128.0f);
-                    const float cc = __builtin_amdgcn_cosf(ph), sn = __builtin_amdgcn_sinf(ph);
-#pragma unroll
-                    for (int kk = 0; kk < 16; ++kk) { const float w = scr[kk * 128 + c]; ac[kk] += w * cc; as[kk] += w * sn; }
-                }
-                u32x4 o0, o1;
-                o0.x = cvt_pk_bf16(ac[0], ac[1]); o0.y = cvt_pk_bf16(ac[2], ac[3]); o0.z = cvt_pk_bf16(ac[4], ac[5]); o0.w = cvt_pk_bf16(ac[6], ac[7]);
-                o1.x = cvt_pk_bf16(ac[8], ac[9]); o1.y = cvt_pk_bf16(ac[10], ac[11]); o1.z = cvt_pk_bf16(ac[12], ac[13]); o1.w = cvt_pk_bf16(ac[14], ac[15]);
-                bf16_t* d0 = Wcs + (size_t)(g * 128 + k2) * 1024 + k0; *(u32x4*)d0 = o0; *(u32x4*)(d0 + 8) = o1;
-                o0.x = cvt_pk_bf16(as[0], as[1]); o0.y = cvt_pk_bf16(as[2], as[3]); o0.z = cvt_pk_bf16(as[4], as[5]); o0.w = cvt_pk_bf16(as[6], as[7]);
-                o1.x = cvt_pk_bf16(as[8], as[9]); o1.y = cvt_pk_bf16(as[10], as[11]); o1.z = cvt_pk_bf16(as[12], as[13]); o1.w = cvt_pk_bf16(as[14], as[15]);
-                bf16_t* d1 = Wcs + (size_t)(512 + g * 128 + k2) * 1024 + k0; *(u32x4*)d1 = o0; *(u32x4*)(d1 + 8) = o1;
-            }
-            LDS_WAIT();
-            continue;
-        }
-        it -= I_WCS;
         if (it < I_DFT) {
             const int k1 = it; bf16_t* dr = (bf16_t*)(ws + WS_DFT) + (size_t)k1 * 4096;
 #pragma unroll 2
@@ -780,6 +893,9 @@
 #ifndef REP_FNET
 #define REP_FNET 1
 #endif
+#ifndef REP_GEMM
+#define REP_GEMM 1
+#endif
 #define GSYNC() do { for (int r_ = 0; r_ < REP_SYNC; ++r_) xcd_barrier(xbar); } while (0)
 
 __global__ void __launch_bounds__(512, 2) fwd_megakernel(Args a) {
@@ -795,26 +911,35 @@
     const float* gains = a.in[1];
     if (tid < 64) ((LAS unsigned*)(lds + 131072))[tid] = 0u;
     __syncthreads();
+    grid.sync();
     XcdBarrier xbar = xcd_barrier_post((unsigned*)ws, (volatile LAS unsigned*)(lds + 131072 + 32));
 
 #if PHMASK & 1
     for (int rp = 0; rp < REP_PRO; ++rp) prologue(a, lds, gw, ngw, wave, lane);
 #endif
-    grid.sync();
+    GSYNC();
 
 #if PHMASK & 2
     {
         pg8::Gemm g{XN, (const bf16_t*)(ws + WS_WP), M, 2560, 1024}; pg8::StaticOrder S; S.init(M, 2560, G, bid);
         EpiProj E{(bf16_t*)(ws + WS_Q0), LOGF, a.in[3]};
         static_assert(WS_V0 == WS_Q0 + (size_t)M * 512 * 2 && WS_GATE == WS_V0 + (size_t)M * 512 * 2, "Q0 | V0 | GATE consecutive");
+        { pg8::gemm_phase<EpiProj, pg8::StaticOrder, true, true>(lds, g, S, E);
+#if REP_GEMM > 1
         pg8::gemm_phase<EpiProj, pg8::StaticOrder, true, true>(lds, g, S, E);
+#endif
+        }
     }
 #endif
 #if PHMASK & 4
     {
         pg8::Gemm g{(const bf16_t*)(ws + WS_WCS), XN, 1024, M, 1024}; pg8::StaticOrder S; S.init(1024, M, G, bid);
         EpiYt E{(bf16_t*)(ws + WS_YT)};
+        { pg8::gemm_phase<EpiYt, pg8::StaticOrder, true, true>(lds, g, S, E);
+#if REP_GEMM > 1
         pg8::gemm_phase<EpiYt, pg8::StaticOrder, true, true>(lds, g, S, E);
+#endif
+        }
     }
 #endif
     GSYNC();
@@ -871,7 +996,11 @@
             {
                 pg8::Gemm g{XN, (const bf16_t*)(ws + WS_WQKV), M, 1536, 1024}; pg8::StaticOrder S; S.init(M, 1536, G, bid);
                 EpiQKV E{(bf16_t*)(ws + WS_QKV1)};
-                pg8::gemm_phase<EpiQKV, pg8::StaticOrder, true, true>(lds, g, S, E);
+                { pg8::gemm_phase<EpiQKV, pg8::StaticOrder, true, true>(lds, g, S, E);
+#if REP_GEMM > 1
+        pg8::gemm_phase<EpiQKV, pg8::StaticOrder, true, true>(lds, g, S, E);
+#endif
+        }
             }
             GSYNC();
 #if PHMASK & 32
@@ -881,25 +1010,25 @@
         }
         {
             pg8::Gemm g{ACAT, (const bf16_t*)(ws + (layer == 0 ? WS_WO0 : WS_WO1)), M, 1024, 1024}; pg8::StaticOrder S; S.init(M, 1024, G, bid);
-            EpiF32 E{MBUF, 1024};
-            pg8::gemm_phase<EpiF32, pg8::StaticOrder, true, true>(lds, g, S, E);
-        }
-        GSYNC();
-        postnorm_rows(layer == 0 ? a.in[0] : a.out, a.out, MBUF, gl + D, gl + 2 * D, XN, gw, ngw, lane);
+            if (layer == 0) { typedef EpiRmsRes<0, 1 * D, 2 * D> EP; EP E{a.in[0], a.out, ws, gains}; pg8::gemm_phase<EP, pg8::StaticOrder, false, true>(lds, g, S, E); }
+            else            { typedef EpiRmsRes<4, 5 * D, 6 * D> EP; EP E{a.out, a.out, ws, gains}; pg8::gemm_phase<EP, pg8::StaticOrder, false, true>(lds, g, S, E); }
+        }
         GSYNC();
         {
             pg8::Gemm g{XN, (const bf16_t*)(ws + WS_W13) + (size_t)layer * W13_STRIDE, M, 5632, 1024}; pg8::StaticOrder S; S.init(M, 5632, G, bid);
             EpiSwiglu E{HB};
-            pg8::gemm_phase<EpiSwiglu, pg8::StaticOrder, true, true>(lds, g, S, E);
+            { pg8::gemm_phase<EpiSwiglu, pg8::StaticOrder, true, true>(lds, g, S, E);
+#if REP_GEMM > 1
+        pg8::gemm_phase<EpiSwiglu, pg8::StaticOrder, true, true>(lds, g, S, E);
+#endif
+        }
         }
         GSYNC();
         {
             pg8::Gemm g{HB, (const bf16_t*)(ws + WS_W2) + (size_t)layer * W2_STRIDE, M, 1024, FF}; pg8::StaticOrder S; S.init(M, 1024, G, bid);
-            EpiF32 E{MBUF, 1024};
-            pg8::gemm_phase<EpiF32, pg8::StaticOrder, true, true>(lds, g, S, E);
-        }
-        GSYNC();
-        postnorm_rows(a.out, a.out, MBUF, gl + 3 * D, layer == 0 ? gains + 4 * D : nullptr, XN, gw, ngw, lane);
+            if (layer == 0) { typedef EpiRmsRes<2, 3 * D, 4 * D> EP; EP E{a.out, a.out, ws, gains}; pg8::gemm_phase<EP, pg8::StaticOrder, false, true>(lds, g, S, E); }
+            else            { typedef EpiRmsRes<6, 7 * D, -1> EP;    EP E{a.out, a.out, ws, gains}; pg8::gemm_phase<EP, pg8::StaticOrder, false, true>(lds, g, S, E); }
+        }
         if (layer == 0) GSYNC();
     }
 }
@@ -919,7 +1048,7 @@
     Args a{};
     for (int i = 0; i < 12; ++i) a.in[i] = (const float*)d_in[i];
     a.out = (float*)d_out; a.ws = (unsigned char*)d_ws;
-    if (hipMemsetAsync(d_ws, 0, 16384, stream) != hipSuccess) { fprintf(stderr, "kernel_launch: memset failed\n"); return; }
+    if (hipMemsetAsync(d_ws, 0, 65536 + 8 * 16384, stream) != hipSuccess) { fprintf(stderr, "kernel_launch: memset failed\n"); return; }
     void* args[] = {&a};
     hipError_t e = hipLaunchCooperativeKernel((const void*)fwd_megakernel, dim3(grid), dim3(512), args, LDS_BYTES, stream);
     if (e != hipSuccess) fprintf(stderr, "cooperative launch failed: %s (grid %d)\n", hipGetErrorString(e), grid);
```
